# Kernel optimization log

Measured on AMD Instinct MI355X. Metric: run time of the kernel, lower is better.

Reference implementation:

```python
"""Hybrid bidirectional encoder trunk (DEPTH layers) applied with the same weights to two request groups.

Each layer:
  h = RMSNorm_pre(x)
  one combined input projection of h -> columns for
     mixer A: global GQA with per-head RMS-normalised q/k and 2-D axial rotary over the token grid
     mixer B: windowed GQA (|t-s| <= 128) with a learned per-head sink logit, 1-D rotary
     mixer C: Hawk/Griffin recurrent branch: centred width-4 depthwise conv -> bidirectional RG-LRU,
              multiplied by a GeLU gate branch
     per-channel merge gates (one D_MODEL-wide sigmoid gate per branch)
  each branch -> its own D_MODEL-wide projection, gated sum, one output projection
  x = x + RMSNorm_post(mixer_out)
  x = x + RMSNorm_post2(SquaredReLU-MLP(RMSNorm_pre2(x)))

Inputs : x_prompt (BATCH, SEQ, D_MODEL), x_sample (DEC_BATCH, DEC_SEQ, D_MODEL), per-layer weights stacked on a
         leading DEPTH axis.
Outputs: (y_prompt (BATCH, SEQ, D_MODEL), y_sample (DEC_BATCH, DEC_SEQ, D_MODEL)).
"""
import jax, jax.numpy as jnp
from jax import lax

D_MODEL = 2048
BATCH = 4
SEQ = 8192
DEPTH = 4
DEC_BATCH = 2
DEC_SEQ = 8192

HEAD_DIM = 128
A_HEADS = 8
A_KV = 2
B_HEADS = 8
B_KV = 2
C_WIDTH = 1024
C_BLOCKS = 8
C_BLOCK_W = C_WIDTH // C_BLOCKS
CONV_W = 4
LRU_C = 8.0
MIX_W = 1024
N_BRANCH = 3
FF = 4 * D_MODEL
WINDOW = 128
Q_BLOCK = 128
GRID_W = 64
ROPE_THETA = 10000.0
EPS = 1e-6

SPLIT_SIZES = (A_HEADS * HEAD_DIM, A_KV * HEAD_DIM, A_KV * HEAD_DIM,
               B_HEADS * HEAD_DIM, B_KV * HEAD_DIM, B_KV * HEAD_DIM,
               C_WIDTH, C_WIDTH, N_BRANCH * D_MODEL)
IN_W = 1024 + 256 + 256 + 1024 + 256 + 256 + 1024 + 1024 + 3 * 2048


def _rms_norm(x, g):
    xf = x.astype(jnp.float32)
    y = xf * lax.rsqrt(jnp.mean(jnp.square(xf), axis=-1, keepdims=True) + EPS)
    return (y * g.astype(jnp.float32)).astype(x.dtype)


def _rope_angles_1d(s):
    t = jnp.arange(s, dtype=jnp.float32)
    inv = ROPE_THETA ** (-jnp.arange(0, HEAD_DIM, 2, dtype=jnp.float32) / HEAD_DIM)
    return t[:, None] * inv[None, :]


def _rope_angles_axial(s):
    rows = s // GRID_W
    row = jnp.repeat(jnp.arange(rows, dtype=jnp.float32), GRID_W)
    col = jnp.tile(jnp.arange(GRID_W, dtype=jnp.float32), rows)
    half = HEAD_DIM // 2
    inv = ROPE_THETA ** (-jnp.arange(0, half, 2, dtype=jnp.float32) / half)
    return jnp.concatenate([row[:, None] * inv[None, :], col[:, None] * inv[None, :]], axis=-1)


def _apply_rope(x, ang):
    cos = jnp.cos(ang)[None, :, None, :]
    sin = jnp.sin(ang)[None, :, None, :]
    x1, x2 = jnp.split(x.astype(jnp.float32), 2, axis=-1)
    return jnp.concatenate([x1 * cos - x2 * sin, x2 * cos + x1 * sin], axis=-1).astype(x.dtype)


def _global_attention(q, k, v):
    b, s, h, d = q.shape
    kvh = k.shape[2]
    g = h // kvh
    nb = s // Q_BLOCK
    scale = d ** -0.5
    qb = q.reshape(b, nb, Q_BLOCK, kvh, g, d).transpose(1, 0, 2, 3, 4, 5)

    def block(qi):
        sc = jnp.einsum('bqhgd,bkhd->bhgqk', qi, k, preferred_element_type=jnp.float32) * scale
        p = jax.nn.softmax(sc, axis=-1)
        return jnp.einsum('bhgqk,bkhd->bqhgd', p.astype(v.dtype), v)

    o = lax.map(block, qb)
    return o.transpose(1, 0, 2, 3, 4, 5).reshape(b, s, h * d)


def _window_attention(q, k, v, sink):
    b, s, h, d = q.shape
    kvh = k.shape[2]
    g = h // kvh
    nb = s // Q_BLOCK
    scale = d ** -0.5
    pad = ((0, 0), (Q_BLOCK, Q_BLOCK), (0, 0), (0, 0))
    kp = jnp.pad(k, pad)
    vp = jnp.pad(v, pad)

    def bands(t):
        return jnp.concatenate(
            [t[:, o * Q_BLOCK: o * Q_BLOCK + s].reshape(b, nb, Q_BLOCK, kvh, d) for o in range(3)], axis=2)

    kb = bands(kp)
    vb = bands(vp)
    qb = q.reshape(b, nb, Q_BLOCK, kvh, g, d)
    sc = jnp.einsum('bnqhgd,bnkhd->bnhgqk', qb, kb, preferred_element_type=jnp.float32) * scale
    blk = jnp.arange(nb)[:, None, None] * Q_BLOCK
    qpos = blk + jnp.arange(Q_BLOCK)[None, :, None]
    kpos = blk - Q_BLOCK + jnp.arange(3 * Q_BLOCK)[None, None, :]
    valid = (jnp.abs(qpos - kpos) <= WINDOW) & (kpos >= 0) & (kpos < s)
    sc = jnp.where(valid[None, :, None, None], sc, -jnp.inf)
    sk = sink.astype(jnp.float32).reshape(kvh, g)[None, None, :, :, None, None]
    m = jnp.maximum(jnp.max(sc, axis=-1, keepdims=True), sk)
    e = jnp.exp(sc - m)
    p = e / (jnp.sum(e, axis=-1, keepdims=True) + jnp.exp(sk - m))
    o = jnp.einsum('bnhgqk,bnkhd->bnqhgd', p.astype(v.dtype), vb)
    return o.reshape(b, s, h * d)


def _lru_combine(c1, c2):
    a1, b1 = c1
    a2, b2 = c2
    return a1 * a2, a2 * b1 + b2


def _rglru_branch(xc, yc, conv_w, conv_b, gate_r_w, gate_r_b, gate_i_w, gate_i_b, lru_lambda):
    b, s, c = xc.shape
    left = CONV_W // 2
    xp = jnp.pad(xc, ((0, 0), (left, CONV_W - 1 - left), (0, 0)))
    u = conv_b
    for j in range(CONV_W):
        u = u + xp[:, j:j + s] * conv_w[j]
    ub = u.reshape(b, s, C_BLOCKS, C_BLOCK_W)
    uf = u.astype(jnp.float32)

    def direction(dd, reverse):
        r = jax.nn.sigmoid((jnp.einsum('bsnc,nce->bsne', ub, gate_r_w[dd]).reshape(b, s, c)
                            + gate_r_b[dd]).astype(jnp.float32))
        i = jax.nn.sigmoid((jnp.einsum('bsnc,nce->bsne', ub, gate_i_w[dd]).reshape(b, s, c)
                            + gate_i_b[dd]).astype(jnp.float32))
        log_a = LRU_C * r * jax.nn.log_sigmoid(lru_lambda[dd].astype(jnp.float32))
        a = jnp.exp(log_a)
        drive = jnp.sqrt(-jnp.expm1(2.0 * log_a)) * (i * uf)
        _, hs = lax.associative_scan(_lru_combine, (a, drive), axis=1, reverse=reverse)
        return hs

    hsum = direction(0, False) + direction(1, True)
    return (hsum * jax.nn.gelu(yc.astype(jnp.float32), approximate=True)).astype(xc.dtype)


def _mixer(h, p):
    b, s, _ = h.shape
    proj = h @ p['w_in']
    parts = []
    off = 0
    for sz in SPLIT_SIZES:
        parts.append(proj[..., off:off + sz])
        off += sz
    qa, ka, va, qb, kb, vb, xc, yc, gates = parts

    ang_ax = _rope_angles_axial(s)
    qa = _apply_rope(_rms_norm(qa.reshape(b, s, A_HEADS, HEAD_DIM), p['q_norm_a']), ang_ax)
    ka = _apply_rope(_rms_norm(ka.reshape(b, s, A_KV, HEAD_DIM), p['k_norm_a']), ang_ax)
    oa = _global_attention(qa, ka, va.reshape(b, s, A_KV, HEAD_DIM))

    ang_1d = _rope_angles_1d(s)
    qb = _apply_rope(qb.reshape(b, s, B_HEADS, HEAD_DIM), ang_1d)
    kb = _apply_rope(kb.reshape(b, s, B_KV, HEAD_DIM), ang_1d)
    ob = _window_attention(qb, kb, vb.reshape(b, s, B_KV, HEAD_DIM), p['sink_b'])

    oc = _rglru_branch(xc, yc, p['conv_w'], p['conv_b'], p['gate_r_w'], p['gate_r_b'],
                       p['gate_i_w'], p['gate_i_b'], p['lru_lambda'])

    g = jax.nn.sigmoid(gates.astype(jnp.float32)).astype(h.dtype).reshape(b, s, N_BRANCH, D_MODEL)
    wb = p['w_branch']
    merged = (g[:, :, 0] * (oa @ wb[0]) + g[:, :, 1] * (ob @ wb[1]) + g[:, :, 2] * (oc @ wb[2]))
    return merged @ p['w_out']


def _mlp(h, w_in, w_out):
    return jnp.square(jax.nn.relu(h @ w_in)) @ w_out


def _trunk(x, layers):
    for p in layers:
        x = x + _rms_norm(_mixer(_rms_norm(x, p['norm_mix_pre']), p), p['norm_mix_post'])
        x = x + _rms_norm(_mlp(_rms_norm(x, p['norm_ffn_pre']), p['w_ffn_in'], p['w_ffn_out']),
                          p['norm_ffn_post'])
    return x


def setup_inputs(seed: int = 0) -> dict:
    key = jax.random.key(seed)
    ks = jax.random.split(key, 24)
    f32 = jnp.float32
    nrm = lambda k, shape, scale: jax.random.normal(k, shape, f32) * scale
    gain = lambda k, shape: 1.0 + 0.05 * jax.random.normal(k, shape, f32)
    a_c = jax.random.uniform(ks[14], (DEPTH, 2, C_WIDTH), f32, 0.9, 0.999)
    a0 = a_c ** (1.0 / LRU_C)
    lru_lambda = jnp.log(a0) - jnp.log1p(-a0)
    return {
        'x_prompt': jax.random.normal(ks[0], (BATCH, SEQ, D_MODEL), f32),
        'x_sample': jax.random.normal(ks[1], (DEC_BATCH, DEC_SEQ, D_MODEL), f32),
        'norm_mix_pre': gain(ks[2], (DEPTH, D_MODEL)),
        'norm_mix_post': gain(ks[3], (DEPTH, D_MODEL)),
        'norm_ffn_pre': gain(ks[4], (DEPTH, D_MODEL)),
        'norm_ffn_post': gain(ks[5], (DEPTH, D_MODEL)),
        'w_in': nrm(ks[6], (DEPTH, D_MODEL, IN_W), D_MODEL ** -0.5),
        'q_norm_a': gain(ks[7], (DEPTH, HEAD_DIM)),
        'k_norm_a': gain(ks[8], (DEPTH, HEAD_DIM)),
        'sink_b': nrm(ks[9], (DEPTH, B_HEADS), 0.5),
        'conv_w': nrm(ks[10], (DEPTH, CONV_W, C_WIDTH), CONV_W ** -0.5),
        'conv_b': nrm(ks[11], (DEPTH, C_WIDTH), 0.01),
        'gate_r_w': nrm(ks[12], (DEPTH, 2, C_BLOCKS, C_BLOCK_W, C_BLOCK_W), C_BLOCK_W ** -0.5),
        'gate_r_b': nrm(ks[13], (DEPTH, 2, C_WIDTH), 0.01),
        'gate_i_w': nrm(ks[15], (DEPTH, 2, C_BLOCKS, C_BLOCK_W, C_BLOCK_W), C_BLOCK_W ** -0.5),
        'gate_i_b': nrm(ks[16], (DEPTH, 2, C_WIDTH), 0.01),
        'lru_lambda': lru_lambda,
        'w_branch': nrm(ks[17], (DEPTH, N_BRANCH, MIX_W, D_MODEL), MIX_W ** -0.5),
        'w_out': nrm(ks[18], (DEPTH, D_MODEL, D_MODEL), D_MODEL ** -0.5),
        'w_ffn_in': nrm(ks[19], (DEPTH, D_MODEL, FF), D_MODEL ** -0.5),
        'w_ffn_out': nrm(ks[20], (DEPTH, FF, D_MODEL), FF ** -0.5),
    }


def reference(x_prompt, x_sample, norm_mix_pre, norm_mix_post, norm_ffn_pre, norm_ffn_post, w_in,
              q_norm_a, k_norm_a, sink_b, conv_w, conv_b, gate_r_w, gate_r_b, gate_i_w, gate_i_b,
              lru_lambda, w_branch, w_out, w_ffn_in, w_ffn_out):
    layers = [dict(norm_mix_pre=norm_mix_pre[l], norm_mix_post=norm_mix_post[l],
                   norm_ffn_pre=norm_ffn_pre[l], norm_ffn_post=norm_ffn_post[l],
                   w_in=w_in[l], q_norm_a=q_norm_a[l], k_norm_a=k_norm_a[l], sink_b=sink_b[l],
                   conv_w=conv_w[l], conv_b=conv_b[l], gate_r_w=gate_r_w[l], gate_r_b=gate_r_b[l],
                   gate_i_w=gate_i_w[l], gate_i_b=gate_i_b[l], lru_lambda=lru_lambda[l],
                   w_branch=w_branch[l], w_out=w_out[l], w_ffn_in=w_ffn_in[l], w_ffn_out=w_ffn_out[l])
              for l in range(DEPTH)]
    y_prompt = _trunk(x_prompt, layers)
    y_sample = _trunk(x_sample, layers)
    return (y_prompt, y_sample)
```

## Files before the change

### kernel.hip

```cpp
#include <hip/hip_runtime.h>
#include <cstdio>
#include <cstdint>

#ifndef PH_MASK
#define PH_MASK 0xFFF
#endif
#ifndef SUBMASK
#define SUBMASK 7
#endif
#ifndef SD_A
#define SD_A 2
#endif
#ifndef SD_B
#define SD_B 1
#endif
#ifndef DUP_MASK
#define DUP_MASK 0
#endif
#define NREP(i) (1 + ((DUP_MASK >> (i)) & 1))
#ifndef MK_SINGLE
#define MK_SINGLE 1
#endif

#define LAS __attribute__((address_space(3)))
#define GAS __attribute__((address_space(1)))
#define CAS __attribute__((address_space(4)))
typedef unsigned short bf16;
typedef short bf16x8 __attribute__((ext_vector_type(8)));
typedef short s16x4 __attribute__((ext_vector_type(4)));
typedef float f32x4 __attribute__((ext_vector_type(4)));
typedef float f32x2 __attribute__((ext_vector_type(2)));
typedef float f32x16 __attribute__((ext_vector_type(16)));
typedef unsigned u32x4 __attribute__((ext_vector_type(4)));
typedef unsigned u32x2 __attribute__((ext_vector_type(2)));

constexpr int DM = 2048, SEQ = 8192, NTOK = 49152, TC = 16384, NCHUNK = 3, DEPTH = 4;
constexpr int INW = 11264, PWD = 5120, GWD = 6144, FFD = 8192, MWD = 1024, HD = 128;
constexpr int QA_OFF = 0, KA_OFF = 1024, VA_OFF = 1280, QB_OFF = 1536, KB_OFF = 2560, VB_OFF = 2816, XC_OFF = 3072, YC_OFF = 4096;
constexpr int NPROMPT_TOK = 32768;
constexpr float EPS = 1e-6f;

constexpr size_t MiB = 1u << 20;
constexpr size_t WS_CTL = 0, CTL_ZERO_BYTES = 1 * MiB;
constexpr size_t WS_WIN = 2 * MiB;
constexpr size_t WS_WBR = 46 * MiB;
constexpr size_t WS_WOUT = 58 * MiB;
constexpr size_t WS_W1 = 66 * MiB;
constexpr size_t WS_W2 = 98 * MiB;
constexpr size_t WS_WG = 130 * MiB;
constexpr size_t WS_SUM = 131 * MiB;
constexpr size_t WS_CAR = 139 * MiB;
constexpr size_t WS_BRS = 143 * MiB;
constexpr size_t WS_H = 727 * MiB;
constexpr size_t WS_P = 271 * MiB;
constexpr size_t WS_G = 431 * MiB;
constexpr size_t WS_O = 623 * MiB;
constexpr size_t WS_TAB1 = 719 * MiB;
constexpr size_t WS_TABA = 723 * MiB;
constexpr size_t WS_END = 919 * MiB;
constexpr int CW_BAR = 4096;

constexpr int LDS_BYTES = 147456;
constexpr int MISC_OFF = 143360;

__device__ __forceinline__ unsigned cvt_pk_bf16(float lo, float hi) { unsigned r; asm volatile("v_cvt_pk_bf16_f32 %0, %1, %2" : "=v"(r) : "v"(lo), "v"(hi)); return r; }
__device__ __forceinline__ float bf_lo(unsigned w) { return __uint_as_float(w << 16); }
__device__ __forceinline__ float bf_hi(unsigned w) { return __uint_as_float(w & 0xffff0000u); }
__device__ __forceinline__ float bf2f(bf16 b) { return __uint_as_float(((unsigned)b) << 16); }
__device__ __forceinline__ float fast_sigmoid(float v) { return __builtin_amdgcn_rcpf(1.0f + __builtin_amdgcn_exp2f(-1.4426950408889634f * v)); }
__device__ __forceinline__ float wave_sum(float v, int lane) {
#pragma unroll
    for (int o = 1; o < 64; o <<= 1) v += __int_as_float(__builtin_amdgcn_ds_bpermute((lane ^ o) << 2, __float_as_int(v)));
    return v;
}

__device__ const double ROPE_F1[64] = {
1.59154943091895346e-01, 1.37822502603982849e-01, 1.19349370211248862e-01, 1.03352296618434064e-01, 8.94994016088910133e-02, 7.75032887553740585e-02, 6.71150830052272551e-02, 5.81192674418762462e-02,
5.03292121044697269e-02, 4.35833029420947638e-02, 3.77415888468699103e-02, 3.26828760272190911e-02, 2.83022152813622411e-02, 2.45087241866802648e-02, 2.12237020815031856e-02, 1.83789966569160986e-02,
1.59154943091895339e-02, 1.37822502603982842e-02, 1.19349370211248869e-02, 1.03352296618434060e-02, 8.94994016088910202e-03, 7.75032887553740654e-03, 6.71150830052272551e-03, 5.81192674418762427e-03,
5.03292121044697286e-03, 4.35833029420947656e-03, 3.77415888468699086e-03, 3.26828760272190893e-03, 2.83022152813622403e-03, 2.45087241866802661e-03, 2.12237020815031847e-03, 1.83789966569160995e-03,
1.59154943091895335e-03, 1.37822502603982846e-03, 1.19349370211248865e-03, 1.03352296618434069e-03, 8.94994016088910115e-04, 7.75032887553740654e-04, 6.71150830052272508e-04, 5.81192674418762427e-04,
5.03292121044697243e-04, 4.35833029420947678e-04, 3.77415888468699086e-04, 3.26828760272190871e-04, 2.83022152813622381e-04, 2.45087241866802661e-04, 2.12237020815031847e-04, 1.83789966569160984e-04,
1.59154943091895346e-04, 1.37822502603982835e-04, 1.19349370211248871e-04, 1.03352296618434063e-04, 8.94994016088910088e-05, 7.75032887553740654e-05, 6.71150830052272508e-05, 5.81192674418762400e-05,
5.03292121044697243e-05, 4.35833029420947644e-05, 3.77415888468699120e-05, 3.26828760272190871e-05, 2.83022152813622381e-05, 2.45087241866802641e-05, 2.12237020815031861e-05, 1.83789966569160984e-05 };
__device__ const double ROPE_FA[32] = {
1.59154943091895346e-01, 1.19349370211248862e-01, 8.94994016088910133e-02, 6.71150830052272551e-02, 5.03292121044697269e-02, 3.77415888468699103e-02, 2.83022152813622411e-02, 2.12237020815031856e-02,
1.59154943091895339e-02, 1.19349370211248869e-02, 8.94994016088910202e-03, 6.71150830052272551e-03, 5.03292121044697286e-03, 3.77415888468699086e-03, 2.83022152813622403e-03, 2.12237020815031847e-03,
1.59154943091895335e-03, 1.19349370211248865e-03, 8.94994016088910115e-04, 6.71150830052272508e-04, 5.03292121044697243e-04, 3.77415888468699086e-04, 2.83022152813622381e-04, 2.12237020815031847e-04,
1.59154943091895346e-04, 1.19349370211248871e-04, 8.94994016088910088e-05, 6.71150830052272508e-05, 5.03292121044697243e-05, 3.77415888468699120e-05, 2.83022152813622381e-05, 2.12237020815031861e-05 };

namespace pg8 {
typedef unsigned short bf16_t;
constexpr int BM = 256, BK = 64, HALF = 128, HTB = HALF * BK * 2, STAGE_BYTES = 8 * HTB, NXCD = 8, WGM = 8;
__host__ __device__ __forceinline__ int lds_byte(int r, int c) { const int st = (r >> 4) * 2 + (c >> 5), rr = r & 15, cc = c & 31, ob = rr * 64 + cc * 2; return st * 1024 + (ob ^ (((ob >> 9) & 1) << 5)); }
__host__ __device__ __forceinline__ void stage_rc(int b, int& R, int& C) { const int st = b / 1024, sb = b % 1024, swz = sb ^ (((sb >> 9) & 1) << 5); R = (st >> 1) * 16 + swz / 64; C = (st & 1) * 32 + (swz % 64) / 2; }
__host__ __device__ __forceinline__ int perm32(int rho) { const int n = rho >> 4, i = rho & 15; return 8 * (i >> 2) + 4 * n + (i & 3); }

struct Unit { int pm, pn, ka, kb, sub; };
struct Gemm { const bf16_t* A; const bf16_t* Bt; int K; };

struct StaticOrder {
    int nM, nN, nwg, G, c;
    __device__ void init(int M, int N, int G_, int c_) { nM = M / BM; nN = N / BM; nwg = nM * nN; G = G_; c = c_; }
    __device__ bool next(int i, Unit& u) const {
        const long L = (long)i * G + c; if (L >= nwg) return false;
        int wgid = (int)L; { const int q = nwg / NXCD, r = nwg % NXCD, xcd = wgid % NXCD, off = wgid / NXCD; wgid = (xcd < r ? xcd * (q + 1) : r * (q + 1) + (xcd - r) * q) + off; }
        const int nig = WGM * nN, gid = wgid / nig, fm = gid * WGM, gsz = (nM - fm) < WGM ? (nM - fm) : WGM;
        u.pm = fm + ((wgid % nig) % gsz); u.pn = (wgid % nig) / gsz; u.ka = u.pm; u.kb = u.pn; u.sub = 0; return true;
    }
};
struct BranchOrder {
    StaticOrder base; int npanel;
    __device__ bool next(int i, Unit& u) const {
        const int t = i / 3, s = i - 3 * t; if (!base.next(t, u)) return false;
        u.sub = s; u.ka = s * npanel + u.pm; u.kb = s * 8 + u.pn; return true;
    }
};

struct EpiIn {
    static constexpr bool PERM = true;
    bf16_t* P; bf16_t* G;
    __device__ __forceinline__ void operator()(const f32x4 (&acc)[2][2][4][2], const Unit& u, int wr, int wc, int fr_, int fq) const {
        int fr = fr_; asm volatile("" : "+v"(fr));
        const int row0 = u.pm * BM + wr * 64 + fr; const bool gate = u.pn >= 20;
        bf16_t* base = gate ? G : P; const int ldc = gate ? GWD : PWD; const int col0 = (gate ? u.pn - 20 : u.pn) * BM + wc * 32 + 8 * fq;
#pragma unroll
        for (int ai = 0; ai < 2; ++ai)
#pragma unroll
            for (int m = 0; m < 4; ++m) { bf16_t* rowp = base + (size_t)(row0 + ai * HALF + m * 16) * ldc + col0;
#pragma unroll
                for (int bj = 0; bj < 2; ++bj) { f32x4 v0 = acc[ai][bj][m][0], v1 = acc[ai][bj][m][1];
                    if (gate) {
#pragma unroll
                        for (int j = 0; j < 4; ++j) { v0[j] = fast_sigmoid(v0[j]); v1[j] = fast_sigmoid(v1[j]); } }
                    u32x4 w; w.x = cvt_pk_bf16(v0[0], v0[1]); w.y = cvt_pk_bf16(v0[2], v0[3]); w.z = cvt_pk_bf16(v1[0], v1[1]); w.w = cvt_pk_bf16(v1[2], v1[3]);
                    *(u32x4*)(rowp + bj * HALF) = w; } }
    }
};
struct EpiBr {
    static constexpr bool PERM = true;
    const bf16_t* G; bf16_t* OUT; float* scratch;
    __device__ __forceinline__ void operator()(const f32x4 (&acc)[2][2][4][2], const Unit& u, int wr, int wc, int fr_, int fq) const {
        int fr = fr_; asm volatile("" : "+v"(fr));
        const int row0 = u.pm * BM + wr * 64 + fr, col0 = u.pn * BM + wc * 32 + 8 * fq; const int sub = u.sub;
        GAS f32x4* sp = (GAS f32x4*)scratch + ((wr * 4 + wc) * 64 + fq * 16 + fr);
#pragma unroll
        for (int ai = 0; ai < 2; ++ai)
#pragma unroll
            for (int m = 0; m < 4; ++m) { const size_t row = (size_t)(row0 + ai * HALF + m * 16);
#pragma unroll
                for (int bj = 0; bj < 2; ++bj) { const int idx = (((ai * 4 + m) * 2 + bj) * 2) * 512;
                    const u32x4 gw = *(const u32x4*)(G + row * GWD + sub * DM + col0 + bj * HALF);
                    f32x4 v0 = acc[ai][bj][m][0] * (f32x4){bf_lo(gw.x), bf_hi(gw.x), bf_lo(gw.y), bf_hi(gw.y)};
                    f32x4 v1 = acc[ai][bj][m][1] * (f32x4){bf_lo(gw.z), bf_hi(gw.z), bf_lo(gw.w), bf_hi(gw.w)};
                    if (sub > 0) { v0 += sp[idx]; v1 += sp[idx + 512]; }
                    if (sub < 2) { sp[idx] = v0; sp[idx + 512] = v1; }
                    else { u32x4 w; w.x = cvt_pk_bf16(v0[0], v0[1]); w.y = cvt_pk_bf16(v0[2], v0[3]); w.z = cvt_pk_bf16(v1[0], v1[1]); w.w = cvt_pk_bf16(v1[2], v1[3]);
                        *(u32x4*)(OUT + row * DM + col0 + bj * HALF) = w; } }
                asm volatile("" ::: "memory"); }
    }
};
struct EpiF32 {
    static constexpr bool PERM = false;
    float* C; int ldc;
    __device__ __forceinline__ void operator()(const f32x4 (&acc)[2][2][4][2], const Unit& u, int wr, int wc, int fr_, int fq) const {
        int fr = fr_; asm volatile("" : "+v"(fr));
        const int row0 = u.pm * BM + wr * 64 + fr, col0 = u.pn * BM + wc * 32 + 4 * fq;
#pragma unroll
        for (int ai = 0; ai < 2; ++ai)
#pragma unroll
            for (int m = 0; m < 4; ++m) { float* rowp = C + (size_t)(row0 + ai * HALF + m * 16) * ldc + col0;
#pragma unroll
                for (int bj = 0; bj < 2; ++bj)
#pragma unroll
                    for (int n = 0; n < 2; ++n) *(f32x4*)(rowp + bj * HALF + n * 16) = acc[ai][bj][m][n]; }
    }
};
struct EpiRelu2 {
    static constexpr bool PERM = true;
    bf16_t* O; int ldc;
    __device__ __forceinline__ void operator()(const f32x4 (&acc)[2][2][4][2], const Unit& u, int wr, int wc, int fr_, int fq) const {
        int fr = fr_; asm volatile("" : "+v"(fr));
        const int row0 = u.pm * BM + wr * 64 + fr, col0 = u.pn * BM + wc * 32 + 8 * fq;
#pragma unroll
        for (int ai = 0; ai < 2; ++ai)
#pragma unroll
            for (int m = 0; m < 4; ++m) { bf16_t* rowp = O + (size_t)(row0 + ai * HALF + m * 16) * ldc + col0;
#pragma unroll
                for (int bj = 0; bj < 2; ++bj) { f32x4 v0 = acc[ai][bj][m][0], v1 = acc[ai][bj][m][1];
#pragma unroll
                    for (int j = 0; j < 4; ++j) { const float a = fmaxf(v0[j], 0.f), b = fmaxf(v1[j], 0.f); v0[j] = a * a; v1[j] = b * b; }
                    u32x4 w; w.x = cvt_pk_bf16(v0[0], v0[1]); w.y = cvt_pk_bf16(v0[2], v0[3]); w.z = cvt_pk_bf16(v1[0], v1[1]); w.w = cvt_pk_bf16(v1[2], v1[3]);
                    *(u32x4*)(rowp + bj * HALF) = w; } }
    }
};

template <class Epi, class Sched, bool ALIGN_EPI = true>
__device__ __forceinline__ void gemm_phase(LAS unsigned char* lds, const Gemm g, const Sched& S, const Epi& E) {
    int tid_ = threadIdx.x; asm volatile("" : "+v"(tid_));
    const int tid = tid_, wid = __builtin_amdgcn_readfirstlane(tid >> 6), lane = tid & 63, wr = wid >> 2, wc = wid & 3, fr = lane & 15, fq = lane >> 4;
    const int K = g.K, nt = K / BK;
    unsigned voffA[2], voffB[2];
#pragma unroll
    for (int i = 0; i < 2; ++i) { int R, C; stage_rc(tid * 16 + i * 8192, R, C); const int Rb = Epi::PERM ? ((R & ~31) + perm32(R & 31)) : R;
        voffA[i] = (unsigned)(R * K + C) * 2u; voffB[i] = (unsigned)(Rb * K + C) * 2u; }
    const size_t kstep = (size_t)(BK * 2);
    const size_t hstep = (size_t)HALF * K * 2;
    const size_t tstep = 2 * hstep;
    const unsigned ldsw = (unsigned)wid * 1024u;
    const int aoff = lds_byte(wr * 64 + fr, fq * 8), boff = lds_byte(wc * 32 + fr, fq * 8);
#define PG8_SA(b, h) (((b) * 2 + (h)) * HTB)
#define PG8_SB(b, h) ((4 + (b) * 2 + (h)) * HTB)
#define PG8_STAGE(bufoff, gbase, voff) do { _Pragma("unroll") for (int _i = 0; _i < 2; ++_i) \
        __builtin_amdgcn_global_load_lds((const unsigned*)((const char*)(gbase) + (voff)[_i]), (LAS unsigned*)(lds + (bufoff) + ldsw + _i * 8192), 16, 0, 0); } while (0)
#define PG8_LDA(dst, b, h) do { _Pragma("unroll") for (int m = 0; m < 4; ++m) _Pragma("unroll") for (int k = 0; k < 2; ++k) dst[m][k] = *(const LAS bf16x8*)(lds + PG8_SA(b, h) + aoff + m * 2048 + k * 1024); } while (0)
#define PG8_LDB(dst, b, h) do { _Pragma("unroll") for (int n = 0; n < 2; ++n) _Pragma("unroll") for (int k = 0; k < 2; ++k) dst[n][k] = *(const LAS bf16x8*)(lds + PG8_SB(b, h) + boff + n * 2048 + k * 1024); } while (0)
#define PG8_MMA(ai, bj, At, Bt) do { __builtin_amdgcn_s_setprio(1); _Pragma("unroll") for (int m = 0; m < 4; ++m) _Pragma("unroll") for (int n = 0; n < 2; ++n) _Pragma("unroll") for (int k = 0; k < 2; ++k) \
        acc[ai][bj][m][n] = __builtin_amdgcn_mfma_f32_16x16x32_bf16(Bt[n][k], At[m][k], acc[ai][bj][m][n], 0, 0, 0); __builtin_amdgcn_s_setprio(0); } while (0)
#define PG8_WAIT_V(n) asm volatile("s_waitcnt vmcnt(" #n ")" ::: "memory")
#define PG8_WAIT_L(n) asm volatile("s_waitcnt lgkmcnt(" #n ")" ::: "memory")
#define PG8_BAR __builtin_amdgcn_s_barrier()
#define PG8_SCHED __builtin_amdgcn_sched_barrier(0)
    Unit cur, nxt; int ui = 0;
    if (!S.next(0, cur)) return;
    f32x4 acc[2][2][4][2];
#pragma unroll
    for (int a = 0; a < 2; ++a)
#pragma unroll
        for (int b = 0; b < 2; ++b)
#pragma unroll
            for (int m = 0; m < 4; ++m)
#pragma unroll
                for (int n = 0; n < 2; ++n) acc[a][b][m][n] = (f32x4){0.f, 0.f, 0.f, 0.f};
    bf16x8 At[4][2], B0[2][2], B1[2][2];
    const char* cA = (const char*)g.A + (size_t)cur.ka * tstep; const char* cB = (const char*)g.Bt + (size_t)cur.kb * tstep;
    PG8_STAGE(PG8_SB(0, 0), cB, voffB); PG8_STAGE(PG8_SB(0, 1), cB + hstep, voffB); PG8_STAGE(PG8_SA(0, 0), cA, voffA); PG8_STAGE(PG8_SA(0, 1), cA + hstep, voffA);
    if (wr == 1) PG8_BAR;
    PG8_WAIT_V(2); PG8_BAR;
    PG8_STAGE(PG8_SB(1, 0), cB + kstep, voffB); PG8_STAGE(PG8_SA(1, 0), cA + kstep, voffA); PG8_STAGE(PG8_SB(1, 1), cB + hstep + kstep, voffB);
    PG8_WAIT_V(6); PG8_BAR;
    for (;;) {
        const bool has_next = S.next(ui + 1, nxt);
        const char* nA = has_next ? (const char*)g.A + (size_t)nxt.ka * tstep : cA; const char* nB = has_next ? (const char*)g.Bt + (size_t)nxt.kb * tstep : cB;
        for (int t = 0; t < nt; t += 2) {
            const bool last = (t == nt - 2);
            const char* a1 = cA + (size_t)(t + 1) * kstep;
            const char* a2 = last ? nA : cA + (size_t)(t + 2) * kstep; const char* b2 = last ? nB : cB + (size_t)(t + 2) * kstep;
            const char* a3 = a2 + kstep; const char* b3 = b2 + kstep;
            PG8_LDB(B0, 0, 0); PG8_LDB(B1, 0, 1); PG8_SCHED; PG8_LDA(At, 0, 0); PG8_STAGE(PG8_SA(1, 1), a1 + hstep, voffA);
            PG8_WAIT_V(8); PG8_WAIT_L(0); PG8_BAR; PG8_MMA(0, 0, At, B0); PG8_MMA(0, 1, At, B1); PG8_BAR; PG8_SCHED;
            PG8_LDA(At, 0, 1); PG8_STAGE(PG8_SB(0, 0), b2, voffB); PG8_STAGE(PG8_SB(0, 1), b2 + hstep, voffB); PG8_STAGE(PG8_SA(0, 0), a2, voffA);
            PG8_WAIT_V(8); PG8_WAIT_L(0); PG8_BAR; PG8_MMA(1, 0, At, B0); PG8_MMA(1, 1, At, B1); PG8_BAR; PG8_SCHED;
            PG8_LDB(B0, 1, 0); PG8_LDB(B1, 1, 1); PG8_SCHED; PG8_LDA(At, 1, 0); PG8_STAGE(PG8_SA(0, 1), a2 + hstep, voffA);
            PG8_WAIT_V(8); PG8_WAIT_L(0); PG8_BAR; PG8_MMA(0, 0, At, B0); PG8_MMA(0, 1, At, B1); PG8_BAR; PG8_SCHED;
            PG8_LDA(At, 1, 1); PG8_STAGE(PG8_SB(1, 0), b3, voffB); PG8_STAGE(PG8_SB(1, 1), b3 + hstep, voffB); PG8_STAGE(PG8_SA(1, 0), a3, voffA);
            PG8_WAIT_V(8); PG8_WAIT_L(0); PG8_BAR; PG8_MMA(1, 0, At, B0); PG8_MMA(1, 1, At, B1); PG8_BAR; PG8_SCHED;
        }
        if constexpr (ALIGN_EPI) { if (wr == 0) PG8_BAR; }
        E(acc, cur, wr, wc, fr, fq);
        if (!has_next) break;
#pragma unroll
        for (int a = 0; a < 2; ++a)
#pragma unroll
            for (int b = 0; b < 2; ++b)
#pragma unroll
                for (int m = 0; m < 4; ++m)
#pragma unroll
                    for (int n = 0; n < 2; ++n) acc[a][b][m][n] = (f32x4){0.f, 0.f, 0.f, 0.f};
        cur = nxt; cA = nA; cB = nB; ++ui;
        if constexpr (ALIGN_EPI) { if (wr == 1) PG8_BAR; }
    }
    PG8_WAIT_V(0);
    if constexpr (!ALIGN_EPI) { if (wr == 0) PG8_BAR; }
    PG8_BAR;
#undef PG8_SA
#undef PG8_SB
#undef PG8_STAGE
#undef PG8_LDA
#undef PG8_LDB
#undef PG8_MMA
#undef PG8_WAIT_V
#undef PG8_WAIT_L
#undef PG8_BAR
#undef PG8_SCHED
}
}

namespace att {
constexpr int D = 128, NW = 8, QBLK = 32, KVBLK = 64;
constexpr float SCALE = 0.088388347648318440f;
constexpr float THR = 8.f;
constexpr int LDQ = PWD, LDK = PWD, LDO = MWD;
constexpr int SHM_V = KVBLK * D * 2, SHM_K = KVBLK * D * 2;
constexpr int OST_PITCH = 272;
constexpr int OST_OFF = 2 * SHM_V + 2 * SHM_K + NW * 64 * 4;
constexpr int ATT_LDS = OST_OFF + NW * 32 * OST_PITCH;
#define KSWZ(row, colB) ((row) * 256 + ((colB) ^ (((row) & 7) << 4)))
#define SBAR() __builtin_amdgcn_sched_barrier(0)
__device__ __forceinline__ int crow(int r, int hi) { return (r & 3) + 8 * (r >> 2) + 4 * hi; }

template <bool MASKED>
__device__ __forceinline__ void partialSM(f32x16& p0, f32x16& p1, float& m_reg, float& mn, float& alpha, int mbase) {
  constexpr float C = SCALE * 1.4426950408889634f;
  if constexpr (MASKED) {
    const float ninf = -__builtin_inff();
#pragma unroll
    for (int r = 0; r < 16; ++r) { const int c = (r & 3) + 8 * (r >> 2);
      p0[r] = ((unsigned)(mbase - c) <= 256u) ? p0[r] : ninf;
      p1[r] = ((unsigned)(mbase - c - 32) <= 256u) ? p1[r] : ninf; }
  }
  float pmax = p0[0];
#pragma unroll
  for (int r = 1; r < 16; ++r) pmax = fmaxf(pmax, p0[r]);
#pragma unroll
  for (int r = 0; r < 16; ++r) pmax = fmaxf(pmax, p1[r]);
  { auto rr = __builtin_amdgcn_permlane32_swap(__float_as_uint(pmax), __float_as_uint(pmax), false, false);
    pmax = fmaxf(__uint_as_float(rr[0]), __uint_as_float(rr[1])); }
  if (__builtin_expect(__all(pmax - m_reg <= THR / SCALE), 1)) { mn = m_reg; alpha = 1.f; }
  else { mn = fmaxf(m_reg, pmax); alpha = __builtin_amdgcn_exp2f((m_reg - mn) * C); m_reg = mn; }
  float mnC = -mn * C;
#pragma unroll
  for (int r = 0; r < 16; ++r) p0[r] = fmaf(p0[r], C, mnC);
#pragma unroll
  for (int r = 0; r < 16; ++r) p1[r] = fmaf(p1[r], C, mnC);
#pragma unroll
  for (int r = 0; r < 16; ++r) p0[r] = __builtin_amdgcn_exp2f(p0[r]);
}
__device__ __forceinline__ void finishSM(f32x16& p0, f32x16& p1, float alpha, float& l_reg, bf16x8& pa0, bf16x8& pa1, bf16x8& pa2, bf16x8& pa3) {
#pragma unroll
  for (int r = 0; r < 16; ++r) p1[r] = __builtin_amdgcn_exp2f(p1[r]);
  float ps = 0;
#pragma unroll
  for (int r = 0; r < 16; ++r) ps += p0[r];
#pragma unroll
  for (int r = 0; r < 16; ++r) ps += p1[r];
  { auto rr = __builtin_amdgcn_permlane32_swap(__float_as_uint(ps), __float_as_uint(ps), false, false);
    ps = __uint_as_float(rr[0]) + __uint_as_float(rr[1]); }
  l_reg = l_reg * alpha + ps;
#define PK4(P, BASE, OUT) do { unsigned a0 = cvt_pk_bf16(P[BASE + 0], P[BASE + 1]), a1 = cvt_pk_bf16(P[BASE + 2], P[BASE + 3]);   \
    unsigned b0 = cvt_pk_bf16(P[BASE + 4], P[BASE + 5]), b1 = cvt_pk_bf16(P[BASE + 6], P[BASE + 7]);                              \
    auto r0 = __builtin_amdgcn_permlane32_swap(a0, b0, false, false); auto r1 = __builtin_amdgcn_permlane32_swap(a1, b1, false, false); \
    u32x4 w = {r0[0], r1[0], r0[1], r1[1]}; OUT = *reinterpret_cast<bf16x8*>(&w); } while (0)
  PK4(p0, 0, pa0); PK4(p0, 8, pa1); PK4(p1, 0, pa2); PK4(p1, 8, pa3);
#undef PK4
}
__device__ __forceinline__ void qkt(f32x16& p0, f32x16& p1, const bf16* Ks, const bf16x8* qr, int r32, int hi) {
  p0 = f32x16{}; p1 = f32x16{};
#pragma unroll
  for (int d0 = 0; d0 < 8; ++d0) { int cb = (d0 * 16 + hi * 8) * 2;
    bf16x8 b0 = *reinterpret_cast<const bf16x8*>((const char*)Ks + KSWZ(r32, cb));
    bf16x8 b1 = *reinterpret_cast<const bf16x8*>((const char*)Ks + KSWZ(32 + r32, cb));
    p0 = __builtin_amdgcn_mfma_f32_32x32x16_bf16(b0, qr[d0], p0, 0, 0, 0);
    p1 = __builtin_amdgcn_mfma_f32_32x32x16_bf16(b1, qr[d0], p1, 0, 0, 0); }
}
__device__ __forceinline__ int v_st(int k, int c) { const int kk = (k & ~0xC) | ((k & 4) << 1) | ((k & 8) >> 1); return ((kk >> 3) * 4 + (c >> 5)) * 512 + ((kk & 7) * 32 + (c & 31)) * 2; }
__device__ __forceinline__ int v_rd_base(int lane) { return ((lane & 3) << 3) | (((lane >> 2) & 3) << 6) | (((lane >> 4) & 1) << 5) | (((lane >> 5) & 1) << 8); }
constexpr int v_rd_off(int d0, int ks, int half) { return d0 * 512 + ks * 4096 + half * 2048; }
template <int OFF> __device__ __forceinline__ s16x4 tr_read(int vb) {
  s16x4 r; asm volatile("ds_read_b64_tr_b16 %0, %1 offset:%2" : "=&v"(r) : "v"(vb), "i"(OFF) : "memory"); return r;
}
template <int D0> __device__ __forceinline__ void pv_one(f32x16& od, int vb, bf16x8 pa0, bf16x8 pa1, bf16x8 pa2, bf16x8 pa3) {
  const s16x4 l0 = tr_read<v_rd_off(D0, 0, 0)>(vb), h0 = tr_read<v_rd_off(D0, 0, 1)>(vb), l1 = tr_read<v_rd_off(D0, 1, 0)>(vb), h1 = tr_read<v_rd_off(D0, 1, 1)>(vb);
  const s16x4 l2 = tr_read<v_rd_off(D0, 2, 0)>(vb), h2 = tr_read<v_rd_off(D0, 2, 1)>(vb), l3 = tr_read<v_rd_off(D0, 3, 0)>(vb), h3 = tr_read<v_rd_off(D0, 3, 1)>(vb);
  asm volatile("s_waitcnt lgkmcnt(0)" ::: "memory"); SBAR();
#define PK(L, H) (bf16x8){L[0], L[1], L[2], L[3], H[0], H[1], H[2], H[3]}
  od = __builtin_amdgcn_mfma_f32_32x32x16_bf16(pa0, PK(l0, h0), od, 0, 0, 0);
  od = __builtin_amdgcn_mfma_f32_32x32x16_bf16(pa1, PK(l1, h1), od, 0, 0, 0);
  od = __builtin_amdgcn_mfma_f32_32x32x16_bf16(pa2, PK(l2, h2), od, 0, 0, 0);
  od = __builtin_amdgcn_mfma_f32_32x32x16_bf16(pa3, PK(l3, h3), od, 0, 0, 0);
#undef PK
}
__device__ __forceinline__ void pv_d0(f32x16* o, int vb, bf16x8 pa0, bf16x8 pa1, bf16x8 pa2, bf16x8 pa3) {
  pv_one<0>(o[0], vb, pa0, pa1, pa2, pa3); pv_one<1>(o[1], vb, pa0, pa1, pa2, pa3); pv_one<2>(o[2], vb, pa0, pa1, pa2, pa3); pv_one<3>(o[3], vb, pa0, pa1, pa2, pa3);
}

template <int MODE, int SD>
__device__ __forceinline__ void attn_unit(const bf16* __restrict__ Qb, const bf16* __restrict__ Kh, const bf16* __restrict__ Vh, bf16* __restrict__ Ob, int NT, int dq0, float sink, char* lds,
                                          const f32x2* __restrict__ tab  , const float* __restrict__ gq  ) {
  int tid_ = threadIdx.x; asm volatile("" : "+v"(tid_));
  const int tid = tid_, wid = tid >> 6, lane = tid & 63, r32 = lane & 31, hi = lane >> 5;
  bf16* V_lds = (bf16*)lds; bf16* K_lds = (bf16*)(lds + 2 * SHM_V);
  float* ws = (float*)(lds + 2 * SHM_V + 2 * SHM_K) + wid * 64; float* li_l = ws; float* al_l = ws + 32;
  float m_reg = MODE ? sink * (1.0f / SCALE) : -1e30f, l_reg = MODE ? 1.0f : 0.0f; f32x16 o[4] = {}; bf16x8 qr[8];
  const bf16* Qw = Qb + (long)(wid * QBLK + r32) * LDQ + hi * 8;
#pragma unroll
  for (int d0 = 0; d0 < 8; ++d0) qr[d0] = *reinterpret_cast<const bf16x8*>(Qw + d0 * 16);
  {
    float rstd = 1.f;
    if constexpr (MODE == 0) {
      float ss = 0.f;
#pragma unroll
      for (int d0 = 0; d0 < 8; ++d0) { const u32x4 w = *reinterpret_cast<const u32x4*>(&qr[d0]);
        const float a0 = bf_lo(w.x), a1 = bf_hi(w.x), a2 = bf_lo(w.y), a3 = bf_hi(w.y), a4 = bf_lo(w.z), a5 = bf_hi(w.z), a6 = bf_lo(w.w), a7 = bf_hi(w.w);
        ss += (a0 * a0 + a1 * a1) + (a2 * a2 + a3 * a3) + (a4 * a4 + a5 * a5) + (a6 * a6 + a7 * a7); }
      { auto rr = __builtin_amdgcn_permlane32_swap(__float_as_uint(ss), __float_as_uint(ss), false, false); ss = __uint_as_float(rr[0]) + __uint_as_float(rr[1]); }
      rstd = 1.0f / sqrtf(ss * (1.0f / D) + EPS);
    }
    const f32x4* tp = (const f32x4*)(tab + (wid * QBLK + r32) * 64 + hi * 8);
#pragma unroll
    for (int d0 = 0; d0 < 4; ++d0) {
      const u32x4 w1 = *reinterpret_cast<const u32x4*>(&qr[d0]), w2 = *reinterpret_cast<const u32x4*>(&qr[d0 + 4]);
      float x1[8] = {bf_lo(w1.x), bf_hi(w1.x), bf_lo(w1.y), bf_hi(w1.y), bf_lo(w1.z), bf_hi(w1.z), bf_lo(w1.w), bf_hi(w1.w)};
      float x2[8] = {bf_lo(w2.x), bf_hi(w2.x), bf_lo(w2.y), bf_hi(w2.y), bf_lo(w2.z), bf_hi(w2.z), bf_lo(w2.w), bf_hi(w2.w)};
      if constexpr (MODE == 0) {
        const f32x4 g1a = *(const f32x4*)(gq + d0 * 16 + hi * 8), g1b = *(const f32x4*)(gq + d0 * 16 + hi * 8 + 4), g2a = *(const f32x4*)(gq + 64 + d0 * 16 + hi * 8), g2b = *(const f32x4*)(gq + 64 + d0 * 16 + hi * 8 + 4);
        const float g1[8] = {g1a.x, g1a.y, g1a.z, g1a.w, g1b.x, g1b.y, g1b.z, g1b.w}, g2[8] = {g2a.x, g2a.y, g2a.z, g2a.w, g2b.x, g2b.y, g2b.z, g2b.w};
#pragma unroll
        for (int e = 0; e < 8; ++e) { x1[e] = x1[e] * rstd * g1[e]; x2[e] = x2[e] * rstd * g2[e]; }
      }
      float o1[8], o2[8];
#pragma unroll
      for (int e2 = 0; e2 < 4; ++e2) { const f32x4 cs = tp[d0 * 8 + e2];
        o1[2 * e2] = x1[2 * e2] * cs.x - x2[2 * e2] * cs.y; o2[2 * e2] = x2[2 * e2] * cs.x + x1[2 * e2] * cs.y;
        o1[2 * e2 + 1] = x1[2 * e2 + 1] * cs.z - x2[2 * e2 + 1] * cs.w; o2[2 * e2 + 1] = x2[2 * e2 + 1] * cs.z + x1[2 * e2 + 1] * cs.w; }
      u32x4 p1, p2; p1.x = cvt_pk_bf16(o1[0], o1[1]); p1.y = cvt_pk_bf16(o1[2], o1[3]); p1.z = cvt_pk_bf16(o1[4], o1[5]); p1.w = cvt_pk_bf16(o1[6], o1[7]);
      p2.x = cvt_pk_bf16(o2[0], o2[1]); p2.y = cvt_pk_bf16(o2[2], o2[3]); p2.z = cvt_pk_bf16(o2[4], o2[5]); p2.w = cvt_pk_bf16(o2[6], o2[7]);
      qr[d0] = *reinterpret_cast<bf16x8*>(&p1); qr[d0 + 4] = *reinterpret_cast<bf16x8*>(&p2);
    }
  }
  const int sr = tid >> 4, sc = (tid & 15) * 8, vst0 = v_st(sr, sc), vst1 = v_st(32 + sr, sc);
  const int vb0 = (int)(uintptr_t)V_lds + v_rd_base(lane);
  const int mb0 = dq0 + wid * QBLK + r32 + 128 - 4 * hi;
  struct { bf16x8 vs0, vs1, ks0, ks1; } sr_[SD];
#define SLOAD(i, k0) do { sr_[i].vs0 = *reinterpret_cast<const bf16x8*>(&Vh[(long)((k0) + sr) * LDK + sc]); sr_[i].vs1 = *reinterpret_cast<const bf16x8*>(&Vh[(long)((k0) + 32 + sr) * LDK + sc]); \
    sr_[i].ks0 = *reinterpret_cast<const bf16x8*>(&Kh[(long)((k0) + sr) * LDK + sc]); sr_[i].ks1 = *reinterpret_cast<const bf16x8*>(&Kh[(long)((k0) + 32 + sr) * LDK + sc]); } while (0)
#define SWRITE(b, i) do { *(bf16x8*)((char*)V_lds + (b) * SHM_V + vst0) = sr_[i].vs0;          \
    *(bf16x8*)((char*)V_lds + (b) * SHM_V + vst1) = sr_[i].vs1; int kc = sc * 2;               \
    *(bf16x8*)((char*)K_lds + (b) * SHM_K + KSWZ(sr, kc)) = sr_[i].ks0;                       \
    *(bf16x8*)((char*)K_lds + (b) * SHM_K + KSWZ(32 + sr, kc)) = sr_[i].ks1; } while (0)
#define SWAIT() do { if constexpr (SD == 2) asm volatile("s_waitcnt vmcnt(4)" ::: "memory"); else asm volatile("s_waitcnt vmcnt(0)" ::: "memory"); } while (0)
#define RESC(a) do { if (__any((a) < 1.f)) { if (hi == 0) al_l[r32] = (a); asm volatile("s_waitcnt lgkmcnt(0)" ::: "memory"); \
    _Pragma("unroll") for (int d = 0; d < 4; ++d) _Pragma("unroll") for (int r = 0; r < 16; ++r) o[d][r] *= al_l[crow(r, hi)]; } } while (0)
#define PSM(P0, P1, MN, AL, J) partialSM<MODE != 0>(P0, P1, m_reg, MN, AL, mb0 - 64 * (J))
  f32x16 pA0, pA1, pB0, pB1; float mnA, mnB, alA, alB; bf16x8 pa0, pa1, pa2, pa3;
  constexpr int SE = 0, SO = SD - 1;
  SLOAD(SE, 0); asm volatile("s_waitcnt vmcnt(0)" ::: "memory"); SWRITE(0, SE); __syncthreads();
  qkt(pA0, pA1, K_lds, qr, r32, hi); PSM(pA0, pA1, mnA, alA, 0);
  SLOAD(SO, KVBLK); if constexpr (SD == 2) { if (2 < NT) SLOAD(SE, 2 * KVBLK); }
  SWAIT(); SWRITE(1, SO); __syncthreads();
  for (int j = 1; j + 1 < NT; j += 2) {
    SBAR(); qkt(pB0, pB1, (bf16*)((char*)K_lds + SHM_K), qr, r32, hi);
    finishSM(pA0, pA1, alA, l_reg, pa0, pa1, pa2, pa3); SBAR();
    SLOAD(SO, (j + SD) * KVBLK); SBAR();
    pv_d0(o, vb0, pa0, pa1, pa2, pa3); PSM(pB0, pB1, mnB, alB, j);
    __syncthreads(); SWAIT(); SWRITE(0, SE);
    RESC(alB); __syncthreads();
    SBAR(); qkt(pA0, pA1, K_lds, qr, r32, hi);
    finishSM(pB0, pB1, alB, l_reg, pa0, pa1, pa2, pa3); SBAR();
    if (SD == 1 || j + 3 < NT) SLOAD(SE, (j + 1 + SD) * KVBLK); SBAR();
    pv_d0(o, vb0 + (int)SHM_V, pa0, pa1, pa2, pa3); PSM(pA0, pA1, mnA, alA, j + 1);
    __syncthreads(); SWAIT(); SWRITE(1, SO);
    RESC(alA); __syncthreads();
  }
  SBAR(); qkt(pB0, pB1, (bf16*)((char*)K_lds + SHM_K), qr, r32, hi);
  finishSM(pA0, pA1, alA, l_reg, pa0, pa1, pa2, pa3); SBAR();
  pv_d0(o, vb0, pa0, pa1, pa2, pa3); PSM(pB0, pB1, mnB, alB, NT - 1);
  __syncthreads(); RESC(alB);
  finishSM(pB0, pB1, alB, l_reg, pa0, pa1, pa2, pa3); SBAR();
  pv_d0(o, vb0 + (int)SHM_V, pa0, pa1, pa2, pa3);
  if (hi == 0) li_l[r32] = l_reg; asm volatile("s_waitcnt lgkmcnt(0)" ::: "memory");
  float rli[16];
#pragma unroll
  for (int r = 0; r < 16; ++r) rli[r] = __builtin_amdgcn_rcpf(li_l[crow(r, hi)]);
  char* ost = lds + OST_OFF + wid * (32 * OST_PITCH);
#pragma unroll
  for (int r = 0; r < 16; ++r) { const int orow = crow(r, hi);
#pragma unroll
    for (int d0 = 0; d0 < 4; ++d0) { const float v = o[d0][r] * rli[r]; *(bf16*)(ost + orow * OST_PITCH + (d0 * 32 + r32) * 2) = (bf16)(cvt_pk_bf16(v, v) & 0xffffu); } }
  asm volatile("s_waitcnt lgkmcnt(0)" ::: "memory");
  bf16* Ow = Ob + (long)(wid * QBLK) * LDO;
#pragma unroll
  for (int i = 0; i < 8; ++i) { const int row = (lane >> 4) + 4 * i, cc = (lane & 15);
    const u32x4 w = *(const u32x4*)(ost + row * OST_PITCH + cc * 16);
    *(u32x4*)(Ow + (long)row * LDO + cc * 8) = w; }
  __syncthreads();
#undef SLOAD
#undef SWRITE
#undef SWAIT
#undef RESC
#undef PSM
}
}

#define XB_TMO      128
#define XB_XCNT(j)  (256  + 64 * (j))
#define XB_XSUB(j)  (1280 + 64 * (j))
#define XB_XGEN(j)  (2304 + 64 * (j))
#define XB_TOP      3328
#define XB_TOPGEN   3392
#define XCD_BAR_WORDS 3456
#define XB_SPIN_CAP (1u << 20)
__device__ __forceinline__ unsigned xb_ld(unsigned* p)              { return __hip_atomic_load(p, __ATOMIC_RELAXED, __HIP_MEMORY_SCOPE_AGENT); }
__device__ __forceinline__ unsigned xb_add(unsigned* p, unsigned v) { return __hip_atomic_fetch_add(p, v, __ATOMIC_RELAXED, __HIP_MEMORY_SCOPE_AGENT); }
__device__ __forceinline__ unsigned xb_xcc_id() { return (unsigned)__builtin_amdgcn_s_getreg((3 << 11) | 20) & 0xFu; }
#define XB_SPIN(cond, bar) do { unsigned _sp = 0; while (cond) { __builtin_amdgcn_s_sleep(1); \
    if ((++_sp & 255u) == 0u) { if (xb_ld(&(bar)[XB_TMO])) break; if (_sp > XB_SPIN_CAP) { atomicAdd(&(bar)[XB_TMO], 1u); break; } } } } while (0)
struct XcdBarrier { unsigned* bar; unsigned x; volatile LAS unsigned* st; };
__device__ __forceinline__ XcdBarrier xcd_barrier_post(unsigned* bar, volatile LAS unsigned* st) {
    XcdBarrier b; b.bar = bar; b.x = xb_xcc_id(); b.st = st;
    if (threadIdx.x == 0) (void)xb_add(&bar[XB_XCNT(b.x)], 1u);
    return b;
}
__device__ __forceinline__ void xcd_barrier_complete(unsigned* bar, unsigned x, unsigned& nloc, unsigned& nx) {
    const unsigned G = gridDim.x * gridDim.y * gridDim.z;
    unsigned sum, cnt, mine, sp = 0u;
    for (;;) {
        sum = 0u; cnt = 0u; mine = 0u;
#pragma unroll
        for (unsigned j = 0; j < 16; ++j) { const unsigned c = xb_ld(&bar[XB_XCNT(j)]); sum += c; cnt += (c > 0u) ? 1u : 0u; mine = (j == x) ? c : mine; }
        if (sum == G) break;
        __builtin_amdgcn_s_sleep(1);
        if ((++sp & 255u) == 0u) { if (xb_ld(&bar[XB_TMO])) break; if (sp > XB_SPIN_CAP) { atomicAdd(&bar[XB_TMO], 1u); break; } }
    }
    nloc = mine > 0u ? mine : 1u; nx = cnt > 0u ? cnt : 1u;
}
__device__ __forceinline__ void xcd_barrier(const XcdBarrier& b) {
    asm volatile("s_waitcnt vmcnt(0)" ::: "memory");
    __syncthreads();
    if (threadIdx.x == 0) {
        unsigned* bar = b.bar;
        __builtin_amdgcn_s_waitcnt(0);
        unsigned nloc = b.st[0], nx = b.st[1];
        if (nloc == 0u) { xcd_barrier_complete(bar, b.x, nloc, nx); b.st[0] = nloc; b.st[1] = nx; }
        const unsigned old = xb_add(&bar[XB_XSUB(b.x)], 1u);
        const unsigned gen = old / nloc;
        if (old + 1u == (gen + 1u) * nloc) {
            __builtin_amdgcn_fence(__ATOMIC_RELEASE, "agent");
            asm volatile("s_waitcnt vmcnt(0)" ::: "memory");
            const unsigned og = xb_add(&bar[XB_TOP], 1u);
            const unsigned tg = og / nx;
            if (og + 1u == (tg + 1u) * nx) xb_add(&bar[XB_TOPGEN], 1u);
            else XB_SPIN(xb_ld(&bar[XB_TOPGEN]) == tg, bar);
            __builtin_amdgcn_fence(__ATOMIC_ACQUIRE, "agent");
            xb_add(&bar[XB_XGEN(b.x)], 1u);
            asm volatile("s_waitcnt vmcnt(0)" ::: "memory");
        } else {
            XB_SPIN(xb_ld(&bar[XB_XGEN(b.x)]) == gen, bar);
            __builtin_amdgcn_fence(__ATOMIC_ACQUIRE, "agent");
            asm volatile("s_waitcnt vmcnt(0)" ::: "memory");
        }
    }
    __syncthreads();
}

__device__ __forceinline__ void transpose_item(const float* W, int K, int N, bf16* WT, LAS float* scr, int item, int lane) {
    const int nblk = N / 32, kb = item / nblk, nb = item % nblk, k0 = 64 * kb, n0 = 32 * nb;
#pragma unroll 8
    for (int i = 0; i < 32; ++i) { const int kk = 2 * i + (lane >> 5); scr[kk * 33 + (lane & 31)] = W[(size_t)(k0 + kk) * N + n0 + (lane & 31)]; }
    asm volatile("s_waitcnt lgkmcnt(0)" ::: "memory");
    const int c = lane & 7;
#pragma unroll
    for (int j = 0; j < 4; ++j) { const int n = (lane >> 3) + 8 * j; const LAS float* s = scr + (8 * c) * 33 + n;
        u32x4 o; o.x = cvt_pk_bf16(s[0 * 33], s[1 * 33]); o.y = cvt_pk_bf16(s[2 * 33], s[3 * 33]); o.z = cvt_pk_bf16(s[4 * 33], s[5 * 33]); o.w = cvt_pk_bf16(s[6 * 33], s[7 * 33]);
        *(u32x4*)(WT + (size_t)(n0 + n) * K + k0 + 8 * c) = o; }
    asm volatile("s_waitcnt lgkmcnt(0)" ::: "memory");
}

struct Args { const float* in[21]; float* out; unsigned char* ws; int lo, hi; };

__device__ __forceinline__ const float* x_in_row(const float* xp, const float* xs, int row) {
    return row < NPROMPT_TOK ? xp + (size_t)row * DM : xs + (size_t)(row - NPROMPT_TOK) * DM;
}

__device__ __forceinline__ void phase_weights(const CAS Args* a, unsigned char* ws, int l, LAS unsigned char* lds, int gw, int NGW, int wave, int lane) {
    LAS float* scr = (LAS float*)(lds + wave * 16384);
    constexpr int I_IN = (DM / 64) * (INW / 32), I_BR = (MWD / 64) * (DM / 32), I_OUT = (DM / 64) * (DM / 32), I_F1 = (DM / 64) * (FFD / 32), I_F2 = (FFD / 64) * (DM / 32), I_G = 32 * 8;
    constexpr int NITEMS = I_IN + 3 * I_BR + I_OUT + I_F1 + I_F2 + I_G;
    for (int it = gw; it < NITEMS; it += NGW) {
        int r = it;
        if (r < I_IN) { transpose_item(a->in[6] + (size_t)l * DM * INW, DM, INW, (bf16*)(ws + WS_WIN), scr, r, lane); continue; } r -= I_IN;
        if (r < 3 * I_BR) { const int b = r / I_BR; transpose_item(a->in[17] + ((size_t)l * 3 + b) * MWD * DM, MWD, DM, (bf16*)(ws + WS_WBR) + (size_t)b * DM * MWD, scr, r - b * I_BR, lane); continue; } r -= 3 * I_BR;
        if (r < I_OUT) { transpose_item(a->in[18] + (size_t)l * DM * DM, DM, DM, (bf16*)(ws + WS_WOUT), scr, r, lane); continue; } r -= I_OUT;
        if (r < I_F1) { transpose_item(a->in[19] + (size_t)l * DM * FFD, DM, FFD, (bf16*)(ws + WS_W1), scr, r, lane); continue; } r -= I_F1;
        if (r < I_F2) { transpose_item(a->in[20] + (size_t)l * FFD * DM, FFD, DM, (bf16*)(ws + WS_W2), scr, r, lane); continue; } r -= I_F2;
        { const int mi = r >> 3, sub = r & 7;
          const int gate = mi >> 4, dd = (mi >> 3) & 1, blk = mi & 7;
          const float* src = (gate ? a->in[14] : a->in[12]) + (((size_t)l * 2 + dd) * 8 + blk) * 16384;
          transpose_item(src, 128, 128, (bf16*)(ws + WS_WG) + ((size_t)(dd * 2 + gate) * 8 + blk) * 16384, scr, sub, lane); }
    }
}

__device__ __forceinline__ void norm_row_to_bf16(const float* xrow, const float* g, bf16* orow, int lane) {
    const f32x4* xr = (const f32x4*)xrow + lane; const f32x4* gr = (const f32x4*)g + lane;
    f32x4 v[8]; float s = 0.f;
#pragma unroll
    for (int j = 0; j < 8; ++j) { v[j] = xr[64 * j]; s += (v[j].x * v[j].x + v[j].y * v[j].y) + (v[j].z * v[j].z + v[j].w * v[j].w); }
    const float rstd = 1.0f / sqrtf(wave_sum(s, lane) * (1.0f / DM) + EPS);
    u32x2* o8 = (u32x2*)orow + lane;
#pragma unroll
    for (int j = 0; j < 8; ++j) { const f32x4 gg = gr[64 * j]; u32x2 w; w.x = cvt_pk_bf16(v[j].x * rstd * gg.x, v[j].y * rstd * gg.y); w.y = cvt_pk_bf16(v[j].z * rstd * gg.z, v[j].w * rstd * gg.w); o8[64 * j] = w; }
}
template <bool SECOND>
__device__ __forceinline__ void resid_norm_row(const float* yrow, const float* xold, float* xout, const float* g1, const float* g2, bf16* hrow, int lane) {
    const f32x4* yr = (const f32x4*)yrow + lane; const f32x4* xr = (const f32x4*)xold + lane; const f32x4* g1r = (const f32x4*)g1 + lane;
    f32x4 v[8]; float s = 0.f;
#pragma unroll
    for (int j = 0; j < 8; ++j) { v[j] = yr[64 * j]; s += (v[j].x * v[j].x + v[j].y * v[j].y) + (v[j].z * v[j].z + v[j].w * v[j].w); }
    const float rstd = 1.0f / sqrtf(wave_sum(s, lane) * (1.0f / DM) + EPS);
    float s2 = 0.f;
#pragma unroll
    for (int j = 0; j < 8; ++j) { const f32x4 gg = g1r[64 * j]; const f32x4 xo = xr[64 * j]; v[j] = xo + v[j] * rstd * gg; ((f32x4*)xout + lane)[64 * j] = v[j];
        s2 += (v[j].x * v[j].x + v[j].y * v[j].y) + (v[j].z * v[j].z + v[j].w * v[j].w); }
    if constexpr (SECOND) {
        const float rstd2 = 1.0f / sqrtf(wave_sum(s2, lane) * (1.0f / DM) + EPS);
        const f32x4* g2r = (const f32x4*)g2 + lane; u32x2* o8 = (u32x2*)hrow + lane;
#pragma unroll
        for (int j = 0; j < 8; ++j) { const f32x4 gg = g2r[64 * j]; u32x2 w; w.x = cvt_pk_bf16(v[j].x * rstd2 * gg.x, v[j].y * rstd2 * gg.y); w.y = cvt_pk_bf16(v[j].z * rstd2 * gg.z, v[j].w * rstd2 * gg.w); o8[64 * j] = w; }
    }
}

__device__ __forceinline__ void krope_token(bf16* prow, const f32x2* taba, const f32x2* tab1, const float* kn, int lane) {
    const f32x2 csa = taba[lane], cs1 = tab1[lane];
    const float kg1 = kn[lane], kg2 = kn[64 + lane];
#pragma unroll
    for (int h = 0; h < 2; ++h) {
        bf16* p = prow + KA_OFF + h * HD;
        const float x1 = bf2f(p[lane]), x2 = bf2f(p[64 + lane]);
        const float rstd = 1.0f / sqrtf(wave_sum(x1 * x1 + x2 * x2, lane) * (1.0f / HD) + EPS);
        const float y1 = x1 * rstd * kg1, y2 = x2 * rstd * kg2;
        const float o1 = y1 * csa.x - y2 * csa.y, o2 = y2 * csa.x + y1 * csa.y;
        p[lane] = (bf16)(cvt_pk_bf16(o1, o1) & 0xffffu); p[64 + lane] = (bf16)(cvt_pk_bf16(o2, o2) & 0xffffu);
    }
#pragma unroll
    for (int h = 0; h < 2; ++h) {
        bf16* p = prow + KB_OFF + h * HD;
        const float x1 = bf2f(p[lane]), x2 = bf2f(p[64 + lane]);
        const float o1 = x1 * cs1.x - x2 * cs1.y, o2 = x2 * cs1.x + x1 * cs1.y;
        p[lane] = (bf16)(cvt_pk_bf16(o1, o1) & 0xffffu); p[64 + lane] = (bf16)(cvt_pk_bf16(o2, o2) & 0xffffu);
    }
}
__device__ __forceinline__ void rope_tables(f32x2* tab1, f32x2* taba, int gtid, int nthr) {
    for (int i = gtid; i < SEQ * 64; i += nthr) {
        const int pos = i >> 6, j = i & 63;
        const double rev1 = (double)pos * ROPE_F1[j];
        const double reva = (double)(j < 32 ? (pos >> 6) : (pos & 63)) * ROPE_FA[j & 31];
        const float f1 = (float)(rev1 - __builtin_floor(rev1)), fa = (float)(reva - __builtin_floor(reva));
        tab1[i] = (f32x2){__builtin_amdgcn_cosf(f1), __builtin_amdgcn_sinf(f1)};
        taba[i] = (f32x2){__builtin_amdgcn_cosf(fa), __builtin_amdgcn_sinf(fa)};
    }
}

struct CParams { const float* conv_w; const float* conv_b; const float* gate_r_b; const float* gate_i_b; const float* lam; const bf16* WG; };
constexpr int CSPAN = 512, NSPAN = SEQ / CSPAN;
template <int PASS, int DIR>
__device__ __forceinline__ void c_sweep(LAS unsigned char* lds, const bf16* P, bf16* OC, const CParams& cp, f32x2* SUM, int seq, int nb, int sp) {
    constexpr int UP = 136;
    LAS bf16* U = (LAS bf16*)lds;
    LAS float* AD = (LAS float*)(lds + 32768);
    int tid_ = threadIdx.x; asm volatile("" : "+v"(tid_));
    const int tid = tid_, wave = tid >> 6, lane = tid & 63;
    const int t0 = tid >> 4, c8 = (tid & 15) * 8, cg8 = nb * 128 + c8;
    LAS float* CW = (LAS float*)(lds + 32768 + 65536);
    for (int i = tid; i < 5 * 128; i += 512) CW[i] = (i < 512) ? cp.conv_w[(i >> 7) * MWD + nb * 128 + (i & 127)] : cp.conv_b[nb * 128 + (i & 127)];
    const int q = wave & 3, th = wave >> 2, r = lane & 31, h = lane >> 5;
    bf16x8 bfr[8], bfi[8];
    { const bf16* wrp = cp.WG + ((size_t)((DIR * 2 + 0) * 8 + nb) * 128 + 32 * q + r) * 128 + 8 * h;
      const bf16* wip = cp.WG + ((size_t)((DIR * 2 + 1) * 8 + nb) * 128 + 32 * q + r) * 128 + 8 * h;
#pragma unroll
      for (int ks = 0; ks < 8; ++ks) { bfr[ks] = *(const bf16x8*)(wrp + 16 * ks); bfi[ks] = *(const bf16x8*)(wip + 16 * ks); } }
    const int ch = 32 * q + r, cg = nb * 128 + ch;
    const float rb = cp.gate_r_b[DIR * MWD + cg], ib = cp.gate_i_b[DIR * MWD + cg], lam = cp.lam[DIR * MWD + cg];
    const float el = __builtin_amdgcn_exp2f(-1.4426950408889634f * lam);
    const float ls8 = -8.0f * (lam > 3.0f ? el * (1.0f - el * (0.5f - el * (1.0f / 3.0f))) : 0.6931471805599453f * __builtin_amdgcn_logf(1.0f + el));
    float hh = 0.f, pp = 1.f;
    if constexpr (PASS == 3) {
        if (tid < 128) {
            const f32x2* sb = SUM + ((size_t)(seq * NSPAN) * 2 + DIR) * MWD + nb * 128 + tid;
            if constexpr (DIR == 0) { for (int s = 0; s < sp; ++s) { const f32x2 v = sb[(size_t)s * 2 * MWD]; hh = v.x * hh + v.y; } }
            else { for (int s = NSPAN - 1; s > sp; --s) { const f32x2 v = sb[(size_t)s * 2 * MWD]; hh = v.x * hh + v.y; } }
        }
    }
    const size_t rowbase = (size_t)seq * SEQ + (size_t)sp * CSPAN;
    const int posbase = sp * CSPAN;
    u32x4 xw[2][4];
#define C_LOADX(tile) do { _Pragma("unroll") for (int hf = 0; hf < 2; ++hf) _Pragma("unroll") for (int j = 0; j < 4; ++j) { const int tt = posbase + (tile) * 64 + t0 + 32 * hf - 2 + j; \
        xw[hf][j] = (tt >= 0 && tt < SEQ) ? *(const u32x4*)(P + ((size_t)seq * SEQ + tt) * PWD + XC_OFF + cg8) : (u32x4){0u, 0u, 0u, 0u}; } } while (0)
    C_LOADX(DIR ? 7 : 0);
    __syncthreads();
    for (int it = 0; it < 8; ++it) {
        const int tile = DIR ? 7 - it : it;
#pragma unroll
        for (int hf = 0; hf < 2; ++hf) {
            float u8[8];
            { const f32x4 b0 = *(const LAS f32x4*)(CW + 512 + c8), b1 = *(const LAS f32x4*)(CW + 512 + c8 + 4); u8[0] = b0.x; u8[1] = b0.y; u8[2] = b0.z; u8[3] = b0.w; u8[4] = b1.x; u8[5] = b1.y; u8[6] = b1.z; u8[7] = b1.w; }
#pragma unroll
            for (int j = 0; j < 4; ++j) { const u32x4 x = xw[hf][j]; const f32x4 w0 = *(const LAS f32x4*)(CW + j * 128 + c8), w1 = *(const LAS f32x4*)(CW + j * 128 + c8 + 4);
                u8[0] += bf_lo(x.x) * w0.x; u8[1] += bf_hi(x.x) * w0.y; u8[2] += bf_lo(x.y) * w0.z; u8[3] += bf_hi(x.y) * w0.w;
                u8[4] += bf_lo(x.z) * w1.x; u8[5] += bf_hi(x.z) * w1.y; u8[6] += bf_lo(x.w) * w1.z; u8[7] += bf_hi(x.w) * w1.w; }
            u32x4 w; w.x = cvt_pk_bf16(u8[0], u8[1]); w.y = cvt_pk_bf16(u8[2], u8[3]); w.z = cvt_pk_bf16(u8[4], u8[5]); w.w = cvt_pk_bf16(u8[6], u8[7]);
            *(LAS u32x4*)(U + (t0 + 32 * hf) * UP + c8) = w;
        }
        if (it < 7) C_LOADX(DIR ? 6 - it : it + 1);
        __syncthreads();
        {
            f32x16 accr = {}, acci = {};
#pragma unroll
            for (int ks = 0; ks < 8; ++ks) {
                const bf16x8 af = *(const LAS bf16x8*)(U + (32 * th + r) * UP + 16 * ks + 8 * h);
                accr = __builtin_amdgcn_mfma_f32_32x32x16_bf16(af, bfr[ks], accr, 0, 0, 0);
                acci = __builtin_amdgcn_mfma_f32_32x32x16_bf16(af, bfi[ks], acci, 0, 0, 0);
            }
            LAS float* pa = AD + ch; LAS float* pd = AD + 64 * 128 + ch;
#pragma unroll
            for (int reg = 0; reg < 16; ++reg) {
                const int tt = 32 * th + (reg & 3) + 8 * (reg >> 2) + 4 * h;
                const float rr = fast_sigmoid(accr[reg] + rb), ii = fast_sigmoid(acci[reg] + ib);
                const float la = ls8 * rr;
                const float av = __builtin_amdgcn_exp2f(1.4426950408889634f * la);
                const float x2 = 2.0f * la;
                const float om = fabsf(x2) < 0.25f ? -x2 * (1.0f + x2 * (0.5f + x2 * ((1.0f / 6.0f) + x2 * ((1.0f / 24.0f) + x2 * ((1.0f / 120.0f) + x2 * (1.0f / 720.0f)))))) : 1.0f - av * av;
                const float uf = bf2f(U[tt * UP + ch]);
                pa[tt * 128] = av; pd[tt * 128] = sqrtf(om) * (ii * uf);
            }
        }
        u32x4 yw[2], ow[2];
        if constexpr (PASS == 3) {
#pragma unroll
            for (int hf = 0; hf < 2; ++hf) { const size_t row = rowbase + tile * 64 + t0 + 32 * hf; yw[hf] = *(const u32x4*)(P + row * PWD + YC_OFF + cg8);
                if constexpr (DIR == 1) ow[hf] = *(const u32x4*)(OC + row * MWD + cg8); }
        }
        __syncthreads();
        if (tid < 128) {
            LAS float* pa = AD + tid; LAS float* pd = AD + 64 * 128 + tid;
#pragma unroll 16
            for (int s = 0; s < 64; ++s) { const int t = DIR ? 63 - s : s; const float av = pa[t * 128], dv = pd[t * 128]; hh = av * hh + dv;
                if constexpr (PASS == 1) pp *= av; else pa[t * 128] = hh; }
        }
        if constexpr (PASS == 3) {
            __syncthreads();
#pragma unroll
            for (int hf = 0; hf < 2; ++hf) { const int t = t0 + 32 * hf; const size_t row = rowbase + tile * 64 + t;
                const u32x4 y4 = yw[hf];
                const float y[8] = {bf_lo(y4.x), bf_hi(y4.x), bf_lo(y4.y), bf_hi(y4.y), bf_lo(y4.z), bf_hi(y4.z), bf_lo(y4.w), bf_hi(y4.w)};
                const LAS float* hp = AD + t * 128 + c8;
                float o[8];
#pragma unroll
                for (int j = 0; j < 8; ++j) { const float z = 0.7978845608028654f * (y[j] + 0.044715f * y[j] * y[j] * y[j]);
                    o[j] = hp[j] * (y[j] * fast_sigmoid(2.0f * z)); }
                if constexpr (DIR == 1) { const u32x4 p4 = ow[hf]; o[0] += bf_lo(p4.x); o[1] += bf_hi(p4.x); o[2] += bf_lo(p4.y); o[3] += bf_hi(p4.y); o[4] += bf_lo(p4.z); o[5] += bf_hi(p4.z); o[6] += bf_lo(p4.w); o[7] += bf_hi(p4.w); }
                u32x4 w; w.x = cvt_pk_bf16(o[0], o[1]); w.y = cvt_pk_bf16(o[2], o[3]); w.z = cvt_pk_bf16(o[4], o[5]); w.w = cvt_pk_bf16(o[6], o[7]);
                *(u32x4*)(OC + row * MWD + cg8) = w; }
        }
    }
#undef C_LOADX
    if constexpr (PASS == 1) { if (tid < 128) SUM[((size_t)(seq * NSPAN + sp) * 2 + DIR) * MWD + nb * 128 + tid] = (f32x2){pp, hh}; }
    __syncthreads();
}

__global__ void __launch_bounds__(512, 2) mk_fwd(Args args) {
    extern __shared__ __attribute__((aligned(16))) unsigned char lds_raw[];
    LAS unsigned char* lds = (LAS unsigned char*)lds_raw;
    {
        volatile LAS unsigned* MISC = (volatile LAS unsigned*)(lds + MISC_OFF);
        for (int u = threadIdx.x; u < (LDS_BYTES - MISC_OFF) / 4; u += 512) MISC[u] = 0u;
        __syncthreads();
    }
#if MK_SINGLE
    XcdBarrier bar = xcd_barrier_post((unsigned*)(args.ws + WS_CTL) + CW_BAR, (volatile LAS unsigned*)(lds + MISC_OFF) + 8);
#define GRID_BAR() xcd_barrier(bar)
#else
#define GRID_BAR() do {} while (0)
#endif
    const int lo = args.lo, hi = args.hi;
    int step = 0;
#define RUN(k) (lo <= (k) && (k) < hi)
#define SEAM(k) do { if (RUN((k) + 1)) GRID_BAR(); } while (0)
#define PHASE_ENTER() int tid = threadIdx.x; asm volatile("" : "+v"(tid)); int bx = blockIdx.x; asm volatile("" : "+s"(bx)); int G = gridDim.x; asm volatile("" : "+s"(G)); const int NGW = G * 8; (void)NGW; \
    const int lane = tid & 63, wave = __builtin_amdgcn_readfirstlane(tid >> 6), gw = bx * 8 + wave; \
    const CAS Args* ap = (const CAS Args*)__builtin_amdgcn_kernarg_segment_ptr(); asm volatile("" : "+s"(ap)); \
    unsigned char* ws = ap->ws; float* out = ap->out; (void)lane; (void)gw; (void)out; \
    bf16* const P = (bf16*)(ws + WS_P); float* const Y = (float*)(ws + WS_P); bf16* const GT = (bf16*)(ws + WS_G); bf16* const O = (bf16*)(ws + WS_O); bf16* const HID = (bf16*)(ws + WS_G); \
    (void)P; (void)Y; (void)GT; (void)O; (void)HID

    for (int l = 0; l < DEPTH; ++l) {
        { const int k = step++; if (RUN(k) && ((PH_MASK >> 0) & 1)) { PHASE_ENTER(); for (int rep_ = 0; rep_ < NREP(0); ++rep_) phase_weights(ap, ws, l, lds, gw, NGW, wave, lane);
            if (l == 0) {
                rope_tables((f32x2*)(ws + WS_TAB1), (f32x2*)(ws + WS_TABA), bx * 512 + tid, G * 512);
                const float* g = ap->in[2];
                for (int row = gw; row < NTOK; row += NGW) norm_row_to_bf16(x_in_row(ap->in[0], ap->in[1], row), g, (bf16*)(ws + WS_H) + (size_t)row * DM, lane); }
            SEAM(k); } }
        for (int c = 0; c < NCHUNK; ++c) {
            const int row0 = c * TC;
            #define HC ((bf16*)(ws + WS_H) + (size_t)c * TC * DM)
            { const int k = step++; if (RUN(k) && ((PH_MASK >> 2) & 1)) { PHASE_ENTER();
                pg8::Gemm g{HC, (bf16*)(ws + WS_WIN), DM}; pg8::StaticOrder S; S.init(TC, INW, G, bx); pg8::EpiIn E{P, GT};
                for (int rep_ = 0; rep_ < NREP(2); ++rep_) pg8::gemm_phase<pg8::EpiIn, pg8::StaticOrder>(lds, g, S, E);
                SEAM(k); } }
            { const int k = step++; if (RUN(k) && ((PH_MASK >> 3) & 1)) { PHASE_ENTER();
                const float* kn = ap->in[8] + (size_t)l * HD;
                for (int m = gw; m < TC; m += NGW) { const int pos = m & (SEQ - 1); krope_token(P + (size_t)m * PWD, (const f32x2*)(ws + WS_TABA) + pos * 64, (const f32x2*)(ws + WS_TAB1) + pos * 64, kn, lane); }
                CParams cp{ap->in[10] + (size_t)l * 4 * MWD, ap->in[11] + (size_t)l * MWD, ap->in[13] + (size_t)l * 2 * MWD, ap->in[15] + (size_t)l * 2 * MWD, ap->in[16] + (size_t)l * 2 * MWD, (bf16*)(ws + WS_WG)};
                for (int rep_ = 0; rep_ < NREP(3); ++rep_) for (int u = bx; u < 2 * 8 * NSPAN; u += G) { const int sp = u & (NSPAN - 1), nb = (u >> 4) & 7, seq = u >> 7;
                    c_sweep<1, 0>(lds, P, nullptr, cp, (f32x2*)(ws + WS_SUM), seq, nb, sp); c_sweep<1, 1>(lds, P, nullptr, cp, (f32x2*)(ws + WS_SUM), seq, nb, sp); }
                SEAM(k); } }
            { const int k = step++; if (RUN(k) && ((PH_MASK >> 5) & 1)) {
                if (SUBMASK & 1) { PHASE_ENTER(); const int xcd = bx & 7, rank = bx >> 3, nrank = G >> 3; for (int rep_ = 0; rep_ < NREP(12); ++rep_) for (int i = rank; i < 64; i += nrank) {
                    const int seq = xcd >> 2, kvh = (xcd >> 1) & 1, head = kvh * 4 + (xcd & 1) * 2 + (i >> 5), qb = i & 31;
                    const bf16* Qb = P + (size_t)(seq * SEQ + qb * 256) * PWD + QA_OFF + head * HD;
                    const bf16* Kh = P + (size_t)(seq * SEQ) * PWD + KA_OFF + kvh * HD; const bf16* Vh = P + (size_t)(seq * SEQ) * PWD + VA_OFF + kvh * HD;
                    att::attn_unit<0, SD_A>(Qb, Kh, Vh, O + (size_t)(seq * SEQ + qb * 256) * MWD + head * HD, SEQ / 64, 0, 0.f, (char*)lds_raw, (const f32x2*)(ws + WS_TABA) + qb * 256 * 64, ap->in[7] + (size_t)l * HD);
                } }
                if (SUBMASK & 2) { PHASE_ENTER(); const int xcd = bx & 7, rank = bx >> 3, nrank = G >> 3; for (int rep_ = 0; rep_ < NREP(13); ++rep_) for (int i = rank; i < 64; i += nrank) {
                    const int seq = xcd >> 2, kvh = (xcd >> 1) & 1, head = kvh * 4 + (xcd & 1) * 2 + (i >> 5), qb = i & 31;
                    const int k0 = (qb == 0) ? 0 : qb * 256 - 128, k1 = (qb == 31) ? SEQ : qb * 256 + 384;
                    const bf16* Qb = P + (size_t)(seq * SEQ + qb * 256) * PWD + QB_OFF + head * HD;
                    const bf16* Kh = P + (size_t)(seq * SEQ + k0) * PWD + KB_OFF + kvh * HD; const bf16* Vh = P + (size_t)(seq * SEQ + k0) * PWD + VB_OFF + kvh * HD;
                    att::attn_unit<1, SD_B>(Qb, Kh, Vh, O + (size_t)TC * MWD + (size_t)(seq * SEQ + qb * 256) * MWD + head * HD, (k1 - k0) / 64, qb * 256 - k0, ap->in[9][l * 8 + head], (char*)lds_raw, (const f32x2*)(ws + WS_TAB1) + qb * 256 * 64, nullptr);
                } }
                if (SUBMASK & 4) { PHASE_ENTER();
                CParams cp{ap->in[10] + (size_t)l * 4 * MWD, ap->in[11] + (size_t)l * MWD, ap->in[13] + (size_t)l * 2 * MWD, ap->in[15] + (size_t)l * 2 * MWD, ap->in[16] + (size_t)l * 2 * MWD, (bf16*)(ws + WS_WG)};
                for (int rep_ = 0; rep_ < NREP(14); ++rep_) for (int u = bx; u < 2 * 8 * NSPAN; u += G) { const int sp = u & (NSPAN - 1), nb = (u >> 4) & 7, seq = u >> 7;
                    c_sweep<3, 0>(lds, P, O + (size_t)2 * TC * MWD, cp, (f32x2*)(ws + WS_SUM), seq, nb, sp); c_sweep<3, 1>(lds, P, O + (size_t)2 * TC * MWD, cp, (f32x2*)(ws + WS_SUM), seq, nb, sp); } }
                SEAM(k); } }
            { const int k = step++; if (RUN(k) && ((PH_MASK >> 6) & 1)) { PHASE_ENTER();
                pg8::Gemm g{O, (bf16*)(ws + WS_WBR), MWD}; pg8::BranchOrder S; S.base.init(TC, DM, G, bx); S.npanel = TC / 256;
                pg8::EpiBr E{GT, HC, (float*)(ws + WS_BRS) + (size_t)bx * 65536};
                for (int rep_ = 0; rep_ < NREP(6); ++rep_) pg8::gemm_phase<pg8::EpiBr, pg8::BranchOrder>(lds, g, S, E);
                SEAM(k); } }
            { const int k = step++; if (RUN(k) && ((PH_MASK >> 7) & 1)) { PHASE_ENTER();
                pg8::Gemm g{HC, (bf16*)(ws + WS_WOUT), DM}; pg8::StaticOrder S; S.init(TC, DM, G, bx); pg8::EpiF32 E{Y, DM};
                for (int rep_ = 0; rep_ < NREP(7); ++rep_) pg8::gemm_phase<pg8::EpiF32, pg8::StaticOrder>(lds, g, S, E);
                SEAM(k); } }
            { const int k = step++; if (RUN(k) && ((PH_MASK >> 8) & 1)) { PHASE_ENTER();
                const float* g1 = ap->in[3] + (size_t)l * DM; const float* g2 = ap->in[4] + (size_t)l * DM;
                for (int m = gw; m < TC; m += NGW) { const int row = row0 + m; const float* xo = (l == 0) ? x_in_row(ap->in[0], ap->in[1], row) : out + (size_t)row * DM;
                    resid_norm_row<true>(Y + (size_t)m * DM, xo, out + (size_t)row * DM, g1, g2, HC + (size_t)m * DM, lane); }
                SEAM(k); } }
            { const int k = step++; if (RUN(k) && ((PH_MASK >> 9) & 1)) { PHASE_ENTER();
                pg8::Gemm g{HC, (bf16*)(ws + WS_W1), DM}; pg8::StaticOrder S; S.init(TC, FFD, G, bx); pg8::EpiRelu2 E{HID, FFD};
                for (int rep_ = 0; rep_ < NREP(9); ++rep_) pg8::gemm_phase<pg8::EpiRelu2, pg8::StaticOrder>(lds, g, S, E);
                SEAM(k); } }
            { const int k = step++; if (RUN(k) && ((PH_MASK >> 10) & 1)) { PHASE_ENTER();
                pg8::Gemm g{HID, (bf16*)(ws + WS_W2), FFD}; pg8::StaticOrder S; S.init(TC, DM, G, bx); pg8::EpiF32 E{Y, DM};
                for (int rep_ = 0; rep_ < NREP(10); ++rep_) pg8::gemm_phase<pg8::EpiF32, pg8::StaticOrder>(lds, g, S, E);
                SEAM(k); } }
            { const int k = step++; if (RUN(k) && ((PH_MASK >> 11) & 1)) { PHASE_ENTER();
                const float* g1 = ap->in[5] + (size_t)l * DM;
                if (l + 1 < DEPTH) { const float* g2 = ap->in[2] + (size_t)(l + 1) * DM;
                    for (int m = gw; m < TC; m += NGW) { const int row = row0 + m; resid_norm_row<true>(Y + (size_t)m * DM, out + (size_t)row * DM, out + (size_t)row * DM, g1, g2, HC + (size_t)m * DM, lane); } }
                else { for (int m = gw; m < TC; m += NGW) { const int row = row0 + m; resid_norm_row<false>(Y + (size_t)m * DM, out + (size_t)row * DM, out + (size_t)row * DM, g1, nullptr, nullptr, lane); } }
                SEAM(k); } }
        }
    }
#undef RUN
#undef SEAM
}
constexpr int NSTEPS = DEPTH * (1 + NCHUNK * 9);

extern "C" void kernel_launch(void* const* d_in, const int* in_sizes, int n_in, void* d_out, int out_size, void* d_ws, size_t ws_size, hipStream_t stream) {
    static int grid = 0;
    if (grid == 0) {
        if (n_in != 21 || out_size != NTOK * DM || ws_size < WS_END) { fprintf(stderr, "kernel_launch: unexpected shapes (n_in %d out %d ws %zu)\n", n_in, out_size, ws_size); grid = -1; return; }
        int dev = 0, cus = 0, per_cu = 0;
        if (hipGetDevice(&dev) != hipSuccess || hipDeviceGetAttribute(&cus, hipDeviceAttributeMultiprocessorCount, dev) != hipSuccess) { grid = -1; return; }
        if (hipFuncSetAttribute((const void*)mk_fwd, hipFuncAttributeMaxDynamicSharedMemorySize, LDS_BYTES) != hipSuccess) { fprintf(stderr, "kernel_launch: hipFuncSetAttribute failed\n"); grid = -1; return; }
        if (hipOccupancyMaxActiveBlocksPerMultiprocessor(&per_cu, (const void*)mk_fwd, 512, LDS_BYTES) != hipSuccess || per_cu < 1) { fprintf(stderr, "kernel_launch: occupancy query says %d\n", per_cu); }
        (void)hipGetLastError();
        grid = cus;
    }
    if (grid < 0) return;
    if (hipMemsetAsync((char*)d_ws + WS_CTL, 0, CTL_ZERO_BYTES, stream) != hipSuccess) return;
    Args a{};
    for (int i = 0; i < 21; ++i) a.in[i] = (const float*)d_in[i];
    a.out = (float*)d_out; a.ws = (unsigned char*)d_ws;
#if MK_SINGLE
    a.lo = 0; a.hi = NSTEPS;
    hipLaunchKernelGGL(mk_fwd, dim3(grid), dim3(512), LDS_BYTES, stream, a);
#else
    for (int s = 0; s < NSTEPS; ++s) { a.lo = s; a.hi = s + 1; hipLaunchKernelGGL(mk_fwd, dim3(grid), dim3(512), LDS_BYTES, stream, a); }
#endif
    const hipError_t le = hipPeekAtLastError();
    if (le != hipSuccess) fprintf(stderr, "kernel_launch: launch failed: %s\n", hipGetErrorName(le));
}
```

Before: 35.05 ms.

## Keep residual stream in bf16, fold pre-norm gains into weights, row-scale in epilogues

The residual stream is now stored in bf16 with a per-row rsqrt scale, instead of an fp32 residual plus a separately normalised bf16 copy. The pre-norm gains are folded into the input and FFN-in weights during transposition, and the GEMM epilogues apply the row scale. Output and FFN-down GEMMs write bf16 instead of fp32, and the residual-norm phase reads and writes bf16, which roughly halves that memory traffic. Separately, the RG-LRU gate math is vectorised in pairs, the scan is batched through registers, and halo loads are made branchless. The cost is bf16 rounding of the residual across layers, which may hurt accuracy.

```diff
diff --git a/kernel.hip b/kernel.hip
--- a/kernel.hip
+++ b/kernel.hip
@@ -51,13 +51,14 @@
 constexpr size_t WS_SUM = 131 * MiB;
 constexpr size_t WS_CAR = 139 * MiB;
 constexpr size_t WS_BRS = 143 * MiB;
-constexpr size_t WS_H = 727 * MiB;
+constexpr size_t WS_XB = 727 * MiB;
+constexpr size_t WS_RS = 919 * MiB;
 constexpr size_t WS_P = 271 * MiB;
 constexpr size_t WS_G = 431 * MiB;
 constexpr size_t WS_O = 623 * MiB;
 constexpr size_t WS_TAB1 = 719 * MiB;
 constexpr size_t WS_TABA = 723 * MiB;
-constexpr size_t WS_END = 919 * MiB;
+constexpr size_t WS_END = 920 * MiB;
 constexpr int CW_BAR = 4096;
 
 constexpr int LDS_BYTES = 147456;
@@ -119,7 +120,7 @@
 
 struct EpiIn {
     static constexpr bool PERM = true;
-    bf16_t* P; bf16_t* G;
+    bf16_t* P; bf16_t* G; const float* rs;
     __device__ __forceinline__ void operator()(const f32x4 (&acc)[2][2][4][2], const Unit& u, int wr, int wc, int fr_, int fq) const {
         int fr = fr_; asm volatile("" : "+v"(fr));
         const int row0 = u.pm * BM + wr * 64 + fr; const bool gate = u.pn >= 20;
@@ -127,9 +128,9 @@
 #pragma unroll
         for (int ai = 0; ai < 2; ++ai)
 #pragma unroll
-            for (int m = 0; m < 4; ++m) { bf16_t* rowp = base + (size_t)(row0 + ai * HALF + m * 16) * ldc + col0;
-#pragma unroll
-                for (int bj = 0; bj < 2; ++bj) { f32x4 v0 = acc[ai][bj][m][0], v1 = acc[ai][bj][m][1];
+            for (int m = 0; m < 4; ++m) { bf16_t* rowp = base + (size_t)(row0 + ai * HALF + m * 16) * ldc + col0; const float rsv = rs[row0 + ai * HALF + m * 16];
+#pragma unroll
+                for (int bj = 0; bj < 2; ++bj) { f32x4 v0 = acc[ai][bj][m][0] * rsv, v1 = acc[ai][bj][m][1] * rsv;
                     if (gate) {
 #pragma unroll
                         for (int j = 0; j < 4; ++j) { v0[j] = fast_sigmoid(v0[j]); v1[j] = fast_sigmoid(v1[j]); } }
@@ -160,23 +161,7 @@
                 asm volatile("" ::: "memory"); }
     }
 };
-struct EpiF32 {
-    static constexpr bool PERM = false;
-    float* C; int ldc;
-    __device__ __forceinline__ void operator()(const f32x4 (&acc)[2][2][4][2], const Unit& u, int wr, int wc, int fr_, int fq) const {
-        int fr = fr_; asm volatile("" : "+v"(fr));
-        const int row0 = u.pm * BM + wr * 64 + fr, col0 = u.pn * BM + wc * 32 + 4 * fq;
-#pragma unroll
-        for (int ai = 0; ai < 2; ++ai)
-#pragma unroll
-            for (int m = 0; m < 4; ++m) { float* rowp = C + (size_t)(row0 + ai * HALF + m * 16) * ldc + col0;
-#pragma unroll
-                for (int bj = 0; bj < 2; ++bj)
-#pragma unroll
-                    for (int n = 0; n < 2; ++n) *(f32x4*)(rowp + bj * HALF + n * 16) = acc[ai][bj][m][n]; }
-    }
-};
-struct EpiRelu2 {
+struct EpiBf16 {
     static constexpr bool PERM = true;
     bf16_t* O; int ldc;
     __device__ __forceinline__ void operator()(const f32x4 (&acc)[2][2][4][2], const Unit& u, int wr, int wc, int fr_, int fq) const {
@@ -187,9 +172,25 @@
 #pragma unroll
             for (int m = 0; m < 4; ++m) { bf16_t* rowp = O + (size_t)(row0 + ai * HALF + m * 16) * ldc + col0;
 #pragma unroll
+                for (int bj = 0; bj < 2; ++bj) { const f32x4 v0 = acc[ai][bj][m][0], v1 = acc[ai][bj][m][1];
+                    u32x4 w; w.x = cvt_pk_bf16(v0[0], v0[1]); w.y = cvt_pk_bf16(v0[2], v0[3]); w.z = cvt_pk_bf16(v1[0], v1[1]); w.w = cvt_pk_bf16(v1[2], v1[3]);
+                    *(u32x4*)(rowp + bj * HALF) = w; } }
+    }
+};
+struct EpiRelu2 {
+    static constexpr bool PERM = true;
+    bf16_t* O; int ldc; const float* rs;
+    __device__ __forceinline__ void operator()(const f32x4 (&acc)[2][2][4][2], const Unit& u, int wr, int wc, int fr_, int fq) const {
+        int fr = fr_; asm volatile("" : "+v"(fr));
+        const int row0 = u.pm * BM + wr * 64 + fr, col0 = u.pn * BM + wc * 32 + 8 * fq;
+#pragma unroll
+        for (int ai = 0; ai < 2; ++ai)
+#pragma unroll
+            for (int m = 0; m < 4; ++m) { bf16_t* rowp = O + (size_t)(row0 + ai * HALF + m * 16) * ldc + col0; const float rsv = rs[row0 + ai * HALF + m * 16];
+#pragma unroll
                 for (int bj = 0; bj < 2; ++bj) { f32x4 v0 = acc[ai][bj][m][0], v1 = acc[ai][bj][m][1];
 #pragma unroll
-                    for (int j = 0; j < 4; ++j) { const float a = fmaxf(v0[j], 0.f), b = fmaxf(v1[j], 0.f); v0[j] = a * a; v1[j] = b * b; }
+                    for (int j = 0; j < 4; ++j) { const float a = fmaxf(v0[j] * rsv, 0.f), b = fmaxf(v1[j] * rsv, 0.f); v0[j] = a * a; v1[j] = b * b; }
                     u32x4 w; w.x = cvt_pk_bf16(v0[0], v0[1]); w.y = cvt_pk_bf16(v0[2], v0[3]); w.z = cvt_pk_bf16(v1[0], v1[1]); w.w = cvt_pk_bf16(v1[2], v1[3]);
                     *(u32x4*)(rowp + bj * HALF) = w; } }
     }
@@ -543,10 +544,10 @@
     __syncthreads();
 }
 
-__device__ __forceinline__ void transpose_item(const float* W, int K, int N, bf16* WT, LAS float* scr, int item, int lane) {
+__device__ __forceinline__ void transpose_item(const float* W, int K, int N, bf16* WT, LAS float* scr, int item, int lane, const float* gk = nullptr) {
     const int nblk = N / 32, kb = item / nblk, nb = item % nblk, k0 = 64 * kb, n0 = 32 * nb;
 #pragma unroll 8
-    for (int i = 0; i < 32; ++i) { const int kk = 2 * i + (lane >> 5); scr[kk * 33 + (lane & 31)] = W[(size_t)(k0 + kk) * N + n0 + (lane & 31)]; }
+    for (int i = 0; i < 32; ++i) { const int kk = 2 * i + (lane >> 5); scr[kk * 33 + (lane & 31)] = W[(size_t)(k0 + kk) * N + n0 + (lane & 31)] * (gk ? gk[k0 + kk] : 1.0f); }
     asm volatile("s_waitcnt lgkmcnt(0)" ::: "memory");
     const int c = lane & 7;
 #pragma unroll
@@ -568,10 +569,10 @@
     constexpr int NITEMS = I_IN + 3 * I_BR + I_OUT + I_F1 + I_F2 + I_G;
     for (int it = gw; it < NITEMS; it += NGW) {
         int r = it;
-        if (r < I_IN) { transpose_item(a->in[6] + (size_t)l * DM * INW, DM, INW, (bf16*)(ws + WS_WIN), scr, r, lane); continue; } r -= I_IN;
+        if (r < I_IN) { transpose_item(a->in[6] + (size_t)l * DM * INW, DM, INW, (bf16*)(ws + WS_WIN), scr, r, lane, a->in[2] + (size_t)l * DM); continue; } r -= I_IN;
         if (r < 3 * I_BR) { const int b = r / I_BR; transpose_item(a->in[17] + ((size_t)l * 3 + b) * MWD * DM, MWD, DM, (bf16*)(ws + WS_WBR) + (size_t)b * DM * MWD, scr, r - b * I_BR, lane); continue; } r -= 3 * I_BR;
         if (r < I_OUT) { transpose_item(a->in[18] + (size_t)l * DM * DM, DM, DM, (bf16*)(ws + WS_WOUT), scr, r, lane); continue; } r -= I_OUT;
-        if (r < I_F1) { transpose_item(a->in[19] + (size_t)l * DM * FFD, DM, FFD, (bf16*)(ws + WS_W1), scr, r, lane); continue; } r -= I_F1;
+        if (r < I_F1) { transpose_item(a->in[19] + (size_t)l * DM * FFD, DM, FFD, (bf16*)(ws + WS_W1), scr, r, lane, a->in[4] + (size_t)l * DM); continue; } r -= I_F1;
         if (r < I_F2) { transpose_item(a->in[20] + (size_t)l * FFD * DM, FFD, DM, (bf16*)(ws + WS_W2), scr, r, lane); continue; } r -= I_F2;
         { const int mi = r >> 3, sub = r & 7;
           const int gate = mi >> 4, dd = (mi >> 3) & 1, blk = mi & 7;
@@ -580,32 +581,44 @@
     }
 }
 
-__device__ __forceinline__ void norm_row_to_bf16(const float* xrow, const float* g, bf16* orow, int lane) {
-    const f32x4* xr = (const f32x4*)xrow + lane; const f32x4* gr = (const f32x4*)g + lane;
+__device__ __forceinline__ void entry_row(const float* xrow, bf16* xb, float* rs, int lane) {
+    const f32x4* xr = (const f32x4*)xrow + lane;
     f32x4 v[8]; float s = 0.f;
 #pragma unroll
     for (int j = 0; j < 8; ++j) { v[j] = xr[64 * j]; s += (v[j].x * v[j].x + v[j].y * v[j].y) + (v[j].z * v[j].z + v[j].w * v[j].w); }
-    const float rstd = 1.0f / sqrtf(wave_sum(s, lane) * (1.0f / DM) + EPS);
-    u32x2* o8 = (u32x2*)orow + lane;
-#pragma unroll
-    for (int j = 0; j < 8; ++j) { const f32x4 gg = gr[64 * j]; u32x2 w; w.x = cvt_pk_bf16(v[j].x * rstd * gg.x, v[j].y * rstd * gg.y); w.y = cvt_pk_bf16(v[j].z * rstd * gg.z, v[j].w * rstd * gg.w); o8[64 * j] = w; }
-}
-template <bool SECOND>
-__device__ __forceinline__ void resid_norm_row(const float* yrow, const float* xold, float* xout, const float* g1, const float* g2, bf16* hrow, int lane) {
-    const f32x4* yr = (const f32x4*)yrow + lane; const f32x4* xr = (const f32x4*)xold + lane; const f32x4* g1r = (const f32x4*)g1 + lane;
-    f32x4 v[8]; float s = 0.f;
-#pragma unroll
-    for (int j = 0; j < 8; ++j) { v[j] = yr[64 * j]; s += (v[j].x * v[j].x + v[j].y * v[j].y) + (v[j].z * v[j].z + v[j].w * v[j].w); }
-    const float rstd = 1.0f / sqrtf(wave_sum(s, lane) * (1.0f / DM) + EPS);
+    u32x2* o8 = (u32x2*)xb + lane;
+#pragma unroll
+    for (int j = 0; j < 8; ++j) { u32x2 w; w.x = cvt_pk_bf16(v[j].x, v[j].y); w.y = cvt_pk_bf16(v[j].z, v[j].w); o8[64 * j] = w; }
+    const float tot = wave_sum(s, lane);
+    if (lane == 0) *rs = __builtin_amdgcn_rsqf(tot * (1.0f / DM) + EPS);
+}
+template <bool LAST>
+__device__ __forceinline__ void resid_norm_row(const bf16* yrow, bf16* xrow, const float* g, float* rs, float* outrow, int lane) {
+    float y[32], x[32]; float s = 0.f;
+#pragma unroll
+    for (int j = 0; j < 4; ++j) { const u32x4 w = ((const u32x4*)yrow)[64 * j + lane];
+        y[8 * j + 0] = bf_lo(w.x); y[8 * j + 1] = bf_hi(w.x); y[8 * j + 2] = bf_lo(w.y); y[8 * j + 3] = bf_hi(w.y); y[8 * j + 4] = bf_lo(w.z); y[8 * j + 5] = bf_hi(w.z); y[8 * j + 6] = bf_lo(w.w); y[8 * j + 7] = bf_hi(w.w); }
+#pragma unroll
+    for (int j = 0; j < 4; ++j) { const u32x4 w = ((const u32x4*)xrow)[64 * j + lane];
+        x[8 * j + 0] = bf_lo(w.x); x[8 * j + 1] = bf_hi(w.x); x[8 * j + 2] = bf_lo(w.y); x[8 * j + 3] = bf_hi(w.y); x[8 * j + 4] = bf_lo(w.z); x[8 * j + 5] = bf_hi(w.z); x[8 * j + 6] = bf_lo(w.w); x[8 * j + 7] = bf_hi(w.w); }
+#pragma unroll
+    for (int i = 0; i < 32; ++i) s += y[i] * y[i];
+    const float rstd = __builtin_amdgcn_rsqf(wave_sum(s, lane) * (1.0f / DM) + EPS);
     float s2 = 0.f;
 #pragma unroll
-    for (int j = 0; j < 8; ++j) { const f32x4 gg = g1r[64 * j]; const f32x4 xo = xr[64 * j]; v[j] = xo + v[j] * rstd * gg; ((f32x4*)xout + lane)[64 * j] = v[j];
-        s2 += (v[j].x * v[j].x + v[j].y * v[j].y) + (v[j].z * v[j].z + v[j].w * v[j].w); }
-    if constexpr (SECOND) {
-        const float rstd2 = 1.0f / sqrtf(wave_sum(s2, lane) * (1.0f / DM) + EPS);
-        const f32x4* g2r = (const f32x4*)g2 + lane; u32x2* o8 = (u32x2*)hrow + lane;
-#pragma unroll
-        for (int j = 0; j < 8; ++j) { const f32x4 gg = g2r[64 * j]; u32x2 w; w.x = cvt_pk_bf16(v[j].x * rstd2 * gg.x, v[j].y * rstd2 * gg.y); w.y = cvt_pk_bf16(v[j].z * rstd2 * gg.z, v[j].w * rstd2 * gg.w); o8[64 * j] = w; }
+    for (int j = 0; j < 4; ++j) { const f32x4 g0 = ((const f32x4*)g)[2 * (64 * j + lane)], g1 = ((const f32x4*)g)[2 * (64 * j + lane) + 1];
+        const float gg[8] = {g0.x, g0.y, g0.z, g0.w, g1.x, g1.y, g1.z, g1.w};
+#pragma unroll
+        for (int e = 0; e < 8; ++e) { const float v = x[8 * j + e] + y[8 * j + e] * rstd * gg[e]; x[8 * j + e] = v; s2 += v * v; } }
+    if constexpr (LAST) {
+#pragma unroll
+        for (int j = 0; j < 4; ++j) { ((f32x4*)outrow)[2 * (64 * j + lane)] = (f32x4){x[8 * j], x[8 * j + 1], x[8 * j + 2], x[8 * j + 3]}; ((f32x4*)outrow)[2 * (64 * j + lane) + 1] = (f32x4){x[8 * j + 4], x[8 * j + 5], x[8 * j + 6], x[8 * j + 7]}; }
+    } else {
+#pragma unroll
+        for (int j = 0; j < 4; ++j) { u32x4 w; w.x = cvt_pk_bf16(x[8 * j], x[8 * j + 1]); w.y = cvt_pk_bf16(x[8 * j + 2], x[8 * j + 3]); w.z = cvt_pk_bf16(x[8 * j + 4], x[8 * j + 5]); w.w = cvt_pk_bf16(x[8 * j + 6], x[8 * j + 7]);
+            ((u32x4*)xrow)[64 * j + lane] = w; }
+        const float r2 = __builtin_amdgcn_rsqf(wave_sum(s2, lane) * (1.0f / DM) + EPS);
+        if (lane == 0) *rs = r2;
     }
 }
 
@@ -659,22 +672,28 @@
 #pragma unroll
       for (int ks = 0; ks < 8; ++ks) { bfr[ks] = *(const bf16x8*)(wrp + 16 * ks); bfi[ks] = *(const bf16x8*)(wip + 16 * ks); } }
     const int ch = 32 * q + r, cg = nb * 128 + ch;
-    const float rb = cp.gate_r_b[DIR * MWD + cg], ib = cp.gate_i_b[DIR * MWD + cg], lam = cp.lam[DIR * MWD + cg];
-    const float el = __builtin_amdgcn_exp2f(-1.4426950408889634f * lam);
+    constexpr float L2E = 1.4426950408889634f;
+    const float rbn = -L2E * cp.gate_r_b[DIR * MWD + cg], ibn = -L2E * cp.gate_i_b[DIR * MWD + cg], lam = cp.lam[DIR * MWD + cg];
+    const float el = __builtin_amdgcn_exp2f(-L2E * lam);
     const float ls8 = -8.0f * (lam > 3.0f ? el * (1.0f - el * (0.5f - el * (1.0f / 3.0f))) : 0.6931471805599453f * __builtin_amdgcn_logf(1.0f + el));
+    const f32x2 ls8e = {ls8 * L2E, ls8 * L2E}, ls82 = {2.0f * ls8, 2.0f * ls8}, rbn2 = {rbn, rbn}, ibn2 = {ibn, ibn};
     float hh = 0.f, pp = 1.f;
     if constexpr (PASS == 3) {
         if (tid < 128) {
             const f32x2* sb = SUM + ((size_t)(seq * NSPAN) * 2 + DIR) * MWD + nb * 128 + tid;
-            if constexpr (DIR == 0) { for (int s = 0; s < sp; ++s) { const f32x2 v = sb[(size_t)s * 2 * MWD]; hh = v.x * hh + v.y; } }
-            else { for (int s = NSPAN - 1; s > sp; --s) { const f32x2 v = sb[(size_t)s * 2 * MWD]; hh = v.x * hh + v.y; } }
+            f32x2 sv[NSPAN];
+#pragma unroll
+            for (int s = 0; s < NSPAN; ++s) sv[s] = sb[(size_t)s * 2 * MWD];
+#pragma unroll
+            for (int s = 0; s < NSPAN; ++s) { const int ss = DIR ? NSPAN - 1 - s : s; const bool use = DIR ? (ss > sp) : (ss < sp); hh = use ? sv[ss].x * hh + sv[ss].y : hh; }
         }
     }
     const size_t rowbase = (size_t)seq * SEQ + (size_t)sp * CSPAN;
     const int posbase = sp * CSPAN;
     u32x4 xw[2][4];
 #define C_LOADX(tile) do { _Pragma("unroll") for (int hf = 0; hf < 2; ++hf) _Pragma("unroll") for (int j = 0; j < 4; ++j) { const int tt = posbase + (tile) * 64 + t0 + 32 * hf - 2 + j; \
-        xw[hf][j] = (tt >= 0 && tt < SEQ) ? *(const u32x4*)(P + ((size_t)seq * SEQ + tt) * PWD + XC_OFF + cg8) : (u32x4){0u, 0u, 0u, 0u}; } } while (0)
+        const int ttc = tt < 0 ? 0 : (tt >= SEQ ? SEQ - 1 : tt); const u32x4 xv = *(const u32x4*)(P + ((size_t)seq * SEQ + ttc) * PWD + XC_OFF + cg8); \
+        const unsigned keep = (tt >= 0 && tt < SEQ) ? 0xffffffffu : 0u; xw[hf][j] = (u32x4){xv.x & keep, xv.y & keep, xv.z & keep, xv.w & keep}; } } while (0)
     C_LOADX(DIR ? 7 : 0);
     __syncthreads();
     for (int it = 0; it < 8; ++it) {
@@ -702,15 +721,19 @@
             }
             LAS float* pa = AD + ch; LAS float* pd = AD + 64 * 128 + ch;
 #pragma unroll
-            for (int reg = 0; reg < 16; ++reg) {
+            for (int reg = 0; reg < 16; reg += 2) {
                 const int tt = 32 * th + (reg & 3) + 8 * (reg >> 2) + 4 * h;
-                const float rr = fast_sigmoid(accr[reg] + rb), ii = fast_sigmoid(acci[reg] + ib);
-                const float la = ls8 * rr;
-                const float av = __builtin_amdgcn_exp2f(1.4426950408889634f * la);
-                const float x2 = 2.0f * la;
-                const float om = fabsf(x2) < 0.25f ? -x2 * (1.0f + x2 * (0.5f + x2 * ((1.0f / 6.0f) + x2 * ((1.0f / 24.0f) + x2 * ((1.0f / 120.0f) + x2 * (1.0f / 720.0f)))))) : 1.0f - av * av;
-                const float uf = bf2f(U[tt * UP + ch]);
-                pa[tt * 128] = av; pd[tt * 128] = sqrtf(om) * (ii * uf);
+                const f32x2 er = (f32x2){accr[reg], accr[reg + 1]} * (-L2E) + rbn2, ei = (f32x2){acci[reg], acci[reg + 1]} * (-L2E) + ibn2;
+                f32x2 rr, ii; rr.x = __builtin_amdgcn_rcpf(1.0f + __builtin_amdgcn_exp2f(er.x)); rr.y = __builtin_amdgcn_rcpf(1.0f + __builtin_amdgcn_exp2f(er.y));
+                ii.x = __builtin_amdgcn_rcpf(1.0f + __builtin_amdgcn_exp2f(ei.x)); ii.y = __builtin_amdgcn_rcpf(1.0f + __builtin_amdgcn_exp2f(ei.y));
+                const f32x2 le = ls8e * rr, x2 = ls82 * rr;
+                f32x2 av; av.x = __builtin_amdgcn_exp2f(le.x); av.y = __builtin_amdgcn_exp2f(le.y);
+                const f32x2 pol = -x2 * (1.0f + x2 * (0.5f + x2 * ((1.0f / 6.0f) + x2 * ((1.0f / 24.0f) + x2 * (1.0f / 120.0f))))), dir = 1.0f - av * av;
+                f32x2 om; om.x = x2.x > -0.25f ? pol.x : dir.x; om.y = x2.y > -0.25f ? pol.y : dir.y;
+                const f32x2 uf = {bf2f(U[tt * UP + ch]), bf2f(U[(tt + 1) * UP + ch])};
+                f32x2 sq; sq.x = __builtin_amdgcn_sqrtf(om.x); sq.y = __builtin_amdgcn_sqrtf(om.y);
+                const f32x2 dr = sq * (ii * uf);
+                pa[tt * 128] = av.x; pa[(tt + 1) * 128] = av.y; pd[tt * 128] = dr.x; pd[(tt + 1) * 128] = dr.y;
             }
         }
         u32x4 yw[2], ow[2];
@@ -722,9 +745,17 @@
         __syncthreads();
         if (tid < 128) {
             LAS float* pa = AD + tid; LAS float* pd = AD + 64 * 128 + tid;
-#pragma unroll 16
-            for (int s = 0; s < 64; ++s) { const int t = DIR ? 63 - s : s; const float av = pa[t * 128], dv = pd[t * 128]; hh = av * hh + dv;
-                if constexpr (PASS == 1) pp *= av; else pa[t * 128] = hh; }
+#pragma unroll
+            for (int s0 = 0; s0 < 64; s0 += 16) {
+                float av[16], dv[16];
+#pragma unroll
+                for (int s = 0; s < 16; ++s) { const int t = DIR ? 63 - (s0 + s) : (s0 + s); av[s] = pa[t * 128]; dv[s] = pd[t * 128]; }
+#pragma unroll
+                for (int s = 0; s < 16; ++s) { hh = av[s] * hh + dv[s]; if constexpr (PASS == 1) pp *= av[s]; else dv[s] = hh; }
+                if constexpr (PASS == 3) {
+#pragma unroll
+                    for (int s = 0; s < 16; ++s) { const int t = DIR ? 63 - (s0 + s) : (s0 + s); pa[t * 128] = dv[s]; } }
+            }
         }
         if constexpr (PASS == 3) {
             __syncthreads();
@@ -769,21 +800,22 @@
     const int lane = tid & 63, wave = __builtin_amdgcn_readfirstlane(tid >> 6), gw = bx * 8 + wave; \
     const CAS Args* ap = (const CAS Args*)__builtin_amdgcn_kernarg_segment_ptr(); asm volatile("" : "+s"(ap)); \
     unsigned char* ws = ap->ws; float* out = ap->out; (void)lane; (void)gw; (void)out; \
-    bf16* const P = (bf16*)(ws + WS_P); float* const Y = (float*)(ws + WS_P); bf16* const GT = (bf16*)(ws + WS_G); bf16* const O = (bf16*)(ws + WS_O); bf16* const HID = (bf16*)(ws + WS_G); \
+    bf16* const P = (bf16*)(ws + WS_P); bf16* const Y = (bf16*)(ws + WS_P); bf16* const GT = (bf16*)(ws + WS_G); bf16* const O = (bf16*)(ws + WS_O); bf16* const HID = (bf16*)(ws + WS_G); \
     (void)P; (void)Y; (void)GT; (void)O; (void)HID
 
     for (int l = 0; l < DEPTH; ++l) {
         { const int k = step++; if (RUN(k) && ((PH_MASK >> 0) & 1)) { PHASE_ENTER(); for (int rep_ = 0; rep_ < NREP(0); ++rep_) phase_weights(ap, ws, l, lds, gw, NGW, wave, lane);
             if (l == 0) {
                 rope_tables((f32x2*)(ws + WS_TAB1), (f32x2*)(ws + WS_TABA), bx * 512 + tid, G * 512);
-                const float* g = ap->in[2];
-                for (int row = gw; row < NTOK; row += NGW) norm_row_to_bf16(x_in_row(ap->in[0], ap->in[1], row), g, (bf16*)(ws + WS_H) + (size_t)row * DM, lane); }
+                for (int row = gw; row < NTOK; row += NGW) entry_row(x_in_row(ap->in[0], ap->in[1], row), (bf16*)(ws + WS_XB) + (size_t)row * DM, (float*)(ws + WS_RS) + row, lane); }
             SEAM(k); } }
         for (int c = 0; c < NCHUNK; ++c) {
             const int row0 = c * TC;
-            #define HC ((bf16*)(ws + WS_H) + (size_t)c * TC * DM)
+            #define XBC ((bf16*)(ws + WS_XB) + (size_t)c * TC * DM)
+            #define RSC ((float*)(ws + WS_RS) + (size_t)c * TC)
+            #define MRG ((bf16*)(ws + WS_P + 64 * MiB))
             { const int k = step++; if (RUN(k) && ((PH_MASK >> 2) & 1)) { PHASE_ENTER();
-                pg8::Gemm g{HC, (bf16*)(ws + WS_WIN), DM}; pg8::StaticOrder S; S.init(TC, INW, G, bx); pg8::EpiIn E{P, GT};
+                pg8::Gemm g{XBC, (bf16*)(ws + WS_WIN), DM}; pg8::StaticOrder S; S.init(TC, INW, G, bx); pg8::EpiIn E{P, GT, RSC};
                 for (int rep_ = 0; rep_ < NREP(2); ++rep_) pg8::gemm_phase<pg8::EpiIn, pg8::StaticOrder>(lds, g, S, E);
                 SEAM(k); } }
             { const int k = step++; if (RUN(k) && ((PH_MASK >> 3) & 1)) { PHASE_ENTER();
@@ -814,31 +846,29 @@
                 SEAM(k); } }
             { const int k = step++; if (RUN(k) && ((PH_MASK >> 6) & 1)) { PHASE_ENTER();
                 pg8::Gemm g{O, (bf16*)(ws + WS_WBR), MWD}; pg8::BranchOrder S; S.base.init(TC, DM, G, bx); S.npanel = TC / 256;
-                pg8::EpiBr E{GT, HC, (float*)(ws + WS_BRS) + (size_t)bx * 65536};
+                pg8::EpiBr E{GT, MRG, (float*)(ws + WS_BRS) + (size_t)bx * 65536};
                 for (int rep_ = 0; rep_ < NREP(6); ++rep_) pg8::gemm_phase<pg8::EpiBr, pg8::BranchOrder>(lds, g, S, E);
                 SEAM(k); } }
             { const int k = step++; if (RUN(k) && ((PH_MASK >> 7) & 1)) { PHASE_ENTER();
-                pg8::Gemm g{HC, (bf16*)(ws + WS_WOUT), DM}; pg8::StaticOrder S; S.init(TC, DM, G, bx); pg8::EpiF32 E{Y, DM};
-                for (int rep_ = 0; rep_ < NREP(7); ++rep_) pg8::gemm_phase<pg8::EpiF32, pg8::StaticOrder>(lds, g, S, E);
+                pg8::Gemm g{MRG, (bf16*)(ws + WS_WOUT), DM}; pg8::StaticOrder S; S.init(TC, DM, G, bx); pg8::EpiBf16 E{Y, DM};
+                for (int rep_ = 0; rep_ < NREP(7); ++rep_) pg8::gemm_phase<pg8::EpiBf16, pg8::StaticOrder>(lds, g, S, E);
                 SEAM(k); } }
             { const int k = step++; if (RUN(k) && ((PH_MASK >> 8) & 1)) { PHASE_ENTER();
-                const float* g1 = ap->in[3] + (size_t)l * DM; const float* g2 = ap->in[4] + (size_t)l * DM;
-                for (int m = gw; m < TC; m += NGW) { const int row = row0 + m; const float* xo = (l == 0) ? x_in_row(ap->in[0], ap->in[1], row) : out + (size_t)row * DM;
-                    resid_norm_row<true>(Y + (size_t)m * DM, xo, out + (size_t)row * DM, g1, g2, HC + (size_t)m * DM, lane); }
+                const float* g1 = ap->in[3] + (size_t)l * DM;
+                for (int m = gw; m < TC; m += NGW) resid_norm_row<false>(Y + (size_t)m * DM, XBC + (size_t)m * DM, g1, RSC + m, nullptr, lane);
                 SEAM(k); } }
             { const int k = step++; if (RUN(k) && ((PH_MASK >> 9) & 1)) { PHASE_ENTER();
-                pg8::Gemm g{HC, (bf16*)(ws + WS_W1), DM}; pg8::StaticOrder S; S.init(TC, FFD, G, bx); pg8::EpiRelu2 E{HID, FFD};
+                pg8::Gemm g{XBC, (bf16*)(ws + WS_W1), DM}; pg8::StaticOrder S; S.init(TC, FFD, G, bx); pg8::EpiRelu2 E{HID, FFD, RSC};
                 for (int rep_ = 0; rep_ < NREP(9); ++rep_) pg8::gemm_phase<pg8::EpiRelu2, pg8::StaticOrder>(lds, g, S, E);
                 SEAM(k); } }
             { const int k = step++; if (RUN(k) && ((PH_MASK >> 10) & 1)) { PHASE_ENTER();
-                pg8::Gemm g{HID, (bf16*)(ws + WS_W2), FFD}; pg8::StaticOrder S; S.init(TC, DM, G, bx); pg8::EpiF32 E{Y, DM};
-                for (int rep_ = 0; rep_ < NREP(10); ++rep_) pg8::gemm_phase<pg8::EpiF32, pg8::StaticOrder>(lds, g, S, E);
+                pg8::Gemm g{HID, (bf16*)(ws + WS_W2), FFD}; pg8::StaticOrder S; S.init(TC, DM, G, bx); pg8::EpiBf16 E{Y, DM};
+                for (int rep_ = 0; rep_ < NREP(10); ++rep_) pg8::gemm_phase<pg8::EpiBf16, pg8::StaticOrder>(lds, g, S, E);
                 SEAM(k); } }
             { const int k = step++; if (RUN(k) && ((PH_MASK >> 11) & 1)) { PHASE_ENTER();
                 const float* g1 = ap->in[5] + (size_t)l * DM;
-                if (l + 1 < DEPTH) { const float* g2 = ap->in[2] + (size_t)(l + 1) * DM;
-                    for (int m = gw; m < TC; m += NGW) { const int row = row0 + m; resid_norm_row<true>(Y + (size_t)m * DM, out + (size_t)row * DM, out + (size_t)row * DM, g1, g2, HC + (size_t)m * DM, lane); } }
-                else { for (int m = gw; m < TC; m += NGW) { const int row = row0 + m; resid_norm_row<false>(Y + (size_t)m * DM, out + (size_t)row * DM, out + (size_t)row * DM, g1, nullptr, nullptr, lane); } }
+                if (l + 1 < DEPTH) { for (int m = gw; m < TC; m += NGW) resid_norm_row<false>(Y + (size_t)m * DM, XBC + (size_t)m * DM, g1, RSC + m, nullptr, lane); }
+                else { for (int m = gw; m < TC; m += NGW) resid_norm_row<true>(Y + (size_t)m * DM, XBC + (size_t)m * DM, g1, nullptr, out + (size_t)(row0 + m) * DM, lane); }
                 SEAM(k); } }
         }
     }
```

New measurement: 33.42 ms. 1.05x faster.
